# Optimization experiments

Hardware: AMD Instinct MI355X
Metric: run time of the kernel (lower is better)

The kernel has to match this reference:

```python
"""Hybrid bidirectional encoder trunk: DEPTH post-norm (DeepNorm) layers. Each layer is one mixer
sub-layer with three parallel token-mixer branches fed by ONE combined input projection of the
residual stream:
  A: 2-D neighbourhood attention over the (ROWS x GRID_W) token grid, window min(8,ROWS) x 16,
     clamped at the borders, learned per-head relative-position bias over the 2-D offset;
  B: multi-head latent attention (low-rank q / kv compression, decoupled rotary key);
  C: differential attention (difference of two softmax maps, learned lambda, per-head RMSNorm).
Every branch is multiplied by its own SiLU gate path, projected to D_MODEL, the three are merged by
per-channel sigmoid gates computed from the input, then one output projection, then
x <- LayerNorm(alpha * x + sublayer(x)).

Inputs: x (BATCH, SEQ, D_MODEL) float32 and per-layer parameters stacked on a leading DEPTH axis.
Output: (BATCH, SEQ, D_MODEL).
"""
import math
import jax, jax.numpy as jnp
from jax import lax
import numpy as np

D_MODEL = 4096
BATCH = 4
SEQ = 4096
DEPTH = 2

GRID_W = 64
HEAD_DIM = 128
ROPE_THETA = 10000.0
Q_BLOCK = 128
LN_EPS = 1e-5
RMS_EPS = 1e-6

NA_HEADS = 8
NA_WIN_ROWS = 8
NA_WIN_COLS = 16
WIDTH_A = NA_HEADS * HEAD_DIM

MLA_HEADS = 8
MLA_Q_RANK = 1536
MLA_KV_RANK = 512
MLA_NOPE = 128
MLA_ROPE = 64
MLA_V = 128
WIDTH_B = MLA_HEADS * MLA_V

DIFF_HEADS = 8
DIFF_QK = 64
DIFF_V = 2 * DIFF_QK
WIDTH_C = DIFF_HEADS * DIFF_V

N_BRANCH = 3
DEEPNORM_ALPHA = (2.0 * DEPTH) ** 0.25
DEEPNORM_BETA = (8.0 * DEPTH) ** -0.25

IN_SPLITS = (
    WIDTH_A, WIDTH_A, WIDTH_A, WIDTH_A,
    MLA_Q_RANK, MLA_KV_RANK, MLA_ROPE, WIDTH_B,
    DIFF_HEADS * 2 * DIFF_QK, DIFF_HEADS * 2 * DIFF_QK, WIDTH_C, WIDTH_C,
    N_BRANCH * D_MODEL,
)
IN_WIDTH = sum(IN_SPLITS)


def _layer_norm(x, g, b):
    xf = x.astype(jnp.float32)
    mu = jnp.mean(xf, axis=-1, keepdims=True)
    var = jnp.mean(jnp.square(xf - mu), axis=-1, keepdims=True)
    return ((xf - mu) * lax.rsqrt(var + LN_EPS) * g + b).astype(x.dtype)


def _rms_norm(x, g):
    xf = x.astype(jnp.float32)
    return (xf * lax.rsqrt(jnp.mean(xf * xf, axis=-1, keepdims=True) + RMS_EPS) * g).astype(x.dtype)


def _rope(x, pos):
    d = x.shape[-1]
    half = d // 2
    inv_freq = ROPE_THETA ** (-jnp.arange(half, dtype=jnp.float32) * 2.0 / d)
    ang = pos.astype(jnp.float32)[:, None] * inv_freq[None, :]
    cos = jnp.cos(ang)[None, :, None, :]
    sin = jnp.sin(ang)[None, :, None, :]
    x1 = x[..., :half].astype(jnp.float32)
    x2 = x[..., half:].astype(jnp.float32)
    return jnp.concatenate([x1 * cos - x2 * sin, x2 * cos + x1 * sin], axis=-1).astype(x.dtype)


def _split_cols(h):
    points = np.cumsum(np.array(IN_SPLITS))[:-1].tolist()
    return jnp.split(h, points, axis=-1)


def _to_blocks(t):
    b, s = t.shape[0], t.shape[1]
    t = t.reshape((b, s // Q_BLOCK, Q_BLOCK) + t.shape[2:])
    return jnp.moveaxis(t, 1, 0)


def _from_blocks(t):
    t = jnp.moveaxis(t, 0, 1)
    return t.reshape((t.shape[0], t.shape[1] * t.shape[2]) + t.shape[3:])


def _dense_attention(q, k, v, scale):
    def one_block(qb):
        sc = jnp.einsum('bqhd,bkhd->bhqk', qb, k, preferred_element_type=jnp.float32) * scale
        p = jax.nn.softmax(sc, axis=-1)
        return jnp.einsum('bhqk,bkhd->bqhd', p.astype(v.dtype), v)
    return _from_blocks(lax.map(one_block, _to_blocks(q)))


def _diff_attention(q1, k1, q2, k2, v, lam, scale):
    def one_block(qs):
        q1b, q2b = qs
        p1 = jax.nn.softmax(jnp.einsum('bqhd,bkhd->bhqk', q1b, k1, preferred_element_type=jnp.float32) * scale, axis=-1)
        p2 = jax.nn.softmax(jnp.einsum('bqhd,bkhd->bhqk', q2b, k2, preferred_element_type=jnp.float32) * scale, axis=-1)
        p = (p1 - lam * p2).astype(v.dtype)
        return jnp.einsum('bhqk,bkhd->bqhd', p, v)
    return _from_blocks(lax.map(one_block, (_to_blocks(q1), _to_blocks(q2))))


def _neighbourhood_attention(q, k, v, rpb):
    b, s, h, d = q.shape
    rows = s // GRID_W
    kh = min(NA_WIN_ROWS, rows)
    kw = NA_WIN_COLS
    qg = q.reshape(b, rows, GRID_W, h, d)
    kg = k.reshape(b, rows, GRID_W, h, d)
    vg = v.reshape(b, rows, GRID_W, h, d)
    r = jnp.arange(rows)
    row_start = jnp.clip(r - kh // 2, 0, rows - kh)
    row_idx = row_start[:, None] + jnp.arange(kh)[None, :]
    k_rows = kg[:, row_idx]
    v_rows = vg[:, row_idx]
    c = jnp.arange(GRID_W)
    col_start = jnp.clip(c - kw // 2, 0, GRID_W - kw)
    col_in = (c[None, :] >= col_start[:, None]) & (c[None, :] < col_start[:, None] + kw)
    dr = row_idx - r[:, None] + (NA_WIN_ROWS - 1)
    dc = jnp.clip(c[None, :] - c[:, None] + (kw - 1), 0, 2 * kw - 2)
    bias = rpb[:, dr[:, None, :, None], dc[None, :, None, :]]
    sc = jnp.einsum('brqhd,brikhd->bhrqik', qg, k_rows, preferred_element_type=jnp.float32) * (d ** -0.5)
    sc = sc + bias[None].astype(jnp.float32)
    sc = jnp.where(col_in[:, None, :], sc, -jnp.inf)
    p = jax.nn.softmax(sc.reshape(b, h, rows, GRID_W, kh * GRID_W), axis=-1)
    p = p.reshape(b, h, rows, GRID_W, kh, GRID_W).astype(v.dtype)
    out = jnp.einsum('bhrqik,brikhd->brqhd', p, v_rows)
    return out.reshape(b, s, h, d)


def _hybrid_layer(x, layer_idx, w_in, w_uq, q_norm, w_ukv, kv_norm, na_rpb,
                  lam_q1, lam_k1, lam_q2, lam_k2, diff_subln,
                  w_o_a, w_o_b, w_o_c, b_merge, w_out, ln_g, ln_b):
    b, s, _ = x.shape
    pos = jnp.arange(s)
    h = jnp.einsum('bsd,dn->bsn', x, w_in)
    (a_q, a_k, a_v, a_gate,
     b_cq, b_ckv, b_krope, b_gate,
     c_q, c_k, c_v, c_gate,
     merge_logits) = _split_cols(h)

    ya = _neighbourhood_attention(a_q.reshape(b, s, NA_HEADS, HEAD_DIM),
                                  a_k.reshape(b, s, NA_HEADS, HEAD_DIM),
                                  a_v.reshape(b, s, NA_HEADS, HEAD_DIM), na_rpb)
    ya = ya.reshape(b, s, WIDTH_A) * jax.nn.silu(a_gate)

    cq = _rms_norm(b_cq, q_norm)
    qb = jnp.einsum('bsr,rn->bsn', cq, w_uq).reshape(b, s, MLA_HEADS, MLA_NOPE + MLA_ROPE)
    qb = jnp.concatenate([qb[..., :MLA_NOPE], _rope(qb[..., MLA_NOPE:], pos)], axis=-1)
    ckv = _rms_norm(b_ckv, kv_norm)
    kv = jnp.einsum('bsr,rn->bsn', ckv, w_ukv).reshape(b, s, MLA_HEADS, MLA_NOPE + MLA_V)
    k_nope, vb = kv[..., :MLA_NOPE], kv[..., MLA_NOPE:]
    k_rope = _rope(b_krope.reshape(b, s, 1, MLA_ROPE), pos)
    kb = jnp.concatenate([k_nope, jnp.broadcast_to(k_rope, (b, s, MLA_HEADS, MLA_ROPE))], axis=-1)
    yb = _dense_attention(qb, kb, vb, (MLA_NOPE + MLA_ROPE) ** -0.5)
    yb = yb.reshape(b, s, WIDTH_B) * jax.nn.silu(b_gate)

    qc = _rope(c_q.reshape(b, s, DIFF_HEADS * 2, DIFF_QK), pos).reshape(b, s, DIFF_HEADS, 2, DIFF_QK)
    kc = _rope(c_k.reshape(b, s, DIFF_HEADS * 2, DIFF_QK), pos).reshape(b, s, DIFF_HEADS, 2, DIFF_QK)
    vc = c_v.reshape(b, s, DIFF_HEADS, DIFF_V)
    lam_init = 0.8 - 0.6 * math.exp(-0.3 * layer_idx)
    lam = (jnp.exp(jnp.sum(lam_q1.astype(jnp.float32) * lam_k1.astype(jnp.float32)))
           - jnp.exp(jnp.sum(lam_q2.astype(jnp.float32) * lam_k2.astype(jnp.float32))) + lam_init)
    yc = _diff_attention(qc[:, :, :, 0], kc[:, :, :, 0], qc[:, :, :, 1], kc[:, :, :, 1], vc, lam, DIFF_QK ** -0.5)
    yc = _rms_norm(yc, diff_subln) * (1.0 - lam_init)
    yc = yc.reshape(b, s, WIDTH_C) * jax.nn.silu(c_gate)

    g = jax.nn.sigmoid(merge_logits + b_merge).reshape(b, s, N_BRANCH, D_MODEL)
    merged = (g[:, :, 0] * jnp.einsum('bsw,wd->bsd', ya, w_o_a)
              + g[:, :, 1] * jnp.einsum('bsw,wd->bsd', yb, w_o_b)
              + g[:, :, 2] * jnp.einsum('bsw,wd->bsd', yc, w_o_c))
    y = jnp.einsum('bsd,de->bse', merged, w_out)

    return _layer_norm(DEEPNORM_ALPHA * x + y, ln_g, ln_b)


def setup_inputs(seed: int = 0) -> dict:
    key = jax.random.key(seed)
    ks = jax.random.split(key, 20)
    f32 = jnp.float32

    def nrm(k, shape, scale):
        return jax.random.normal(k, shape, f32) * scale

    return {
        "x": nrm(ks[0], (BATCH, SEQ, D_MODEL), 1.0),
        "w_in": nrm(ks[1], (DEPTH, D_MODEL, IN_WIDTH), D_MODEL ** -0.5),
        "w_uq": nrm(ks[2], (DEPTH, MLA_Q_RANK, MLA_HEADS * (MLA_NOPE + MLA_ROPE)), MLA_Q_RANK ** -0.5),
        "q_norm": 1.0 + nrm(ks[3], (DEPTH, MLA_Q_RANK), 0.02),
        "w_ukv": nrm(ks[4], (DEPTH, MLA_KV_RANK, MLA_HEADS * (MLA_NOPE + MLA_V)), MLA_KV_RANK ** -0.5),
        "kv_norm": 1.0 + nrm(ks[5], (DEPTH, MLA_KV_RANK), 0.02),
        "na_rpb": nrm(ks[6], (DEPTH, NA_HEADS, 2 * NA_WIN_ROWS - 1, 2 * NA_WIN_COLS - 1), 0.05),
        "lam_q1": nrm(ks[7], (DEPTH, DIFF_QK), 0.1),
        "lam_k1": nrm(ks[8], (DEPTH, DIFF_QK), 0.1),
        "lam_q2": nrm(ks[9], (DEPTH, DIFF_QK), 0.1),
        "lam_k2": nrm(ks[10], (DEPTH, DIFF_QK), 0.1),
        "diff_subln": 1.0 + nrm(ks[11], (DEPTH, DIFF_V), 0.02),
        "w_o_a": nrm(ks[12], (DEPTH, WIDTH_A, D_MODEL), WIDTH_A ** -0.5 * DEEPNORM_BETA),
        "w_o_b": nrm(ks[13], (DEPTH, WIDTH_B, D_MODEL), WIDTH_B ** -0.5 * DEEPNORM_BETA),
        "w_o_c": nrm(ks[14], (DEPTH, WIDTH_C, D_MODEL), WIDTH_C ** -0.5 * DEEPNORM_BETA),
        "b_merge": nrm(ks[15], (DEPTH, N_BRANCH * D_MODEL), 0.02),
        "w_out": nrm(ks[16], (DEPTH, D_MODEL, D_MODEL), D_MODEL ** -0.5 * DEEPNORM_BETA),
        "ln_g": 1.0 + nrm(ks[17], (DEPTH, D_MODEL), 0.02),
        "ln_b": nrm(ks[18], (DEPTH, D_MODEL), 0.02),
    }


def reference(x, w_in, w_uq, q_norm, w_ukv, kv_norm, na_rpb, lam_q1, lam_k1, lam_q2, lam_k2,
              diff_subln, w_o_a, w_o_b, w_o_c, b_merge, w_out, ln_g, ln_b):
    for l in range(DEPTH):
        x = _hybrid_layer(x, l, w_in[l], w_uq[l], q_norm[l], w_ukv[l], kv_norm[l], na_rpb[l],
                          lam_q1[l], lam_k1[l], lam_q2[l], lam_k2[l], diff_subln[l],
                          w_o_a[l], w_o_b[l], w_o_c[l], b_merge[l], w_out[l], ln_g[l], ln_b[l])
    return x
```

## Files before the change

kernel.hip:

```cpp
#include <hip/hip_runtime.h>
#include <cstdio>
#include <cstdint>
#ifndef MK_ONE_LAUNCH
#define MK_ONE_LAUNCH 1
#endif
namespace pg8 {
#define PG8_LAS __attribute__((address_space(3)))
typedef unsigned short bf16_t;
typedef short bf16x8 __attribute__((ext_vector_type(8)));
typedef float f32x4 __attribute__((ext_vector_type(4)));
typedef unsigned u32x4 __attribute__((ext_vector_type(4)));
constexpr int BM = 256, BK = 64, HALF = 128, HTB = HALF * BK * 2  , STAGE_BYTES = 8 * HTB, NXCD = 8, WGM = 8;

__host__ __device__ __forceinline__ int lds_byte(int r, int c) { const int st = (r >> 4) * 2 + (c >> 5), rr = r & 15, cc = c & 31, ob = rr * 64 + cc * 2; return st * 1024 + (ob ^ (((ob >> 9) & 1) << 5)); }
__host__ __device__ __forceinline__ void stage_rc(int b, int& R, int& C) { const int st = b / 1024, sb = b % 1024, swz = sb ^ (((sb >> 9) & 1) << 5); R = (st >> 1) * 16 + swz / 64; C = (st & 1) * 32 + (swz % 64) / 2; }
__host__ __device__ __forceinline__ int perm32(int rho) { const int n = rho >> 4, i = rho & 15; return 8 * (i >> 2) + 4 * n + (i & 3); }

struct Unit { int pm, pn; };
struct Gemm { const bf16_t* A; const bf16_t* Bt; int M, N, K; };

struct StaticOrder {
    int nM, nN, nwg, G, c;
    __host__ __device__ void init(int M, int N, int G_, int c_) { nM = M / BM; nN = N / BM; nwg = nM * nN; G = G_; c = c_; }
    __host__ __device__ bool next(int i, Unit& u) const {
        const long L = (long)i * G + c; if (L >= nwg) return false;
        int wgid = (int)L; { const int q = nwg / NXCD, r = nwg % NXCD, xcd = wgid % NXCD, off = wgid / NXCD; wgid = (xcd < r ? xcd * (q + 1) : r * (q + 1) + (xcd - r) * q) + off; }
        const int nig = WGM * nN, gid = wgid / nig, fm = gid * WGM, gsz = (nM - fm) < WGM ? (nM - fm) : WGM;
        u.pm = fm + ((wgid % nig) % gsz); u.pn = (wgid % nig) / gsz; return true;
    }
    __device__ __forceinline__ void a_ready(const Unit&) const {}
    __device__ __forceinline__ void done(const Unit&) const {}
};

__device__ __forceinline__ unsigned cvt_pk_bf16(float lo, float hi) { unsigned r; asm volatile("v_cvt_pk_bf16_f32 %0, %1, %2" : "=v"(r) : "v"(lo), "v"(hi)); return r; }
typedef float f32x2 __attribute__((ext_vector_type(2)));
__device__ __forceinline__ f32x2 gelu_pk(f32x2 v) {
    const f32x2 av = __builtin_elementwise_abs(v), d = av * 0.2316418882f + 1.0f;
    f32x2 t; t.x = __builtin_amdgcn_rcpf(d.x); t.y = __builtin_amdgcn_rcpf(d.y);
    f32x2 q = t * 0.5307027145f + (-0.7265760135f); q = q * t + 0.7107068705f; q = q * t + (-0.142248368f); q = q * t + 0.127414796f; q = q * t;
    const f32x2 s = (v * v) * (-0.72134752044f);
    f32x2 e; e.x = __builtin_amdgcn_exp2f(s.x); e.y = __builtin_amdgcn_exp2f(s.y);
    const f32x2 m = v * (q * e), r = v - m;
    f32x2 o; o.x = v.x < 0.f ? m.x : r.x; o.y = v.y < 0.f ? m.y : r.y; return o;
}

template <int ACT  > struct EpiBf16 {
    static constexpr bool PERM = true, AFTER_DRAIN = false; static_assert(ACT == 0 || ACT == 1, "EpiBf16: ACT is 0 (none) or 1 (gelu_pk)");
    bf16_t* O; int ldc; const float* bias; int split_cols; size_t split_stride; float scale0;
    __device__ __forceinline__ void operator()(const f32x4 (&acc)[2][2][4][2], const Unit& u, int wr, int wc, int fr, int fq) const {
        const int row0 = u.pm * BM + wr * 64 + fr; int colt = u.pn * BM; bf16_t* base = O;
        float sc = 1.f; if (split_cols) { const int t = colt / split_cols; base += (size_t)t * split_stride; colt -= t * split_cols; if (t == 0) sc = scale0; }
        const int col0 = colt + wc * 32 + 8 * fq, bcol0 = u.pn * BM + wc * 32 + 8 * fq;
        f32x4 bv[2][2];
#pragma unroll
        for (int bj = 0; bj < 2; ++bj)
#pragma unroll
            for (int n = 0; n < 2; ++n) bv[bj][n] = bias ? *(const f32x4*)(bias + bcol0 + bj * HALF + 4 * n) : (f32x4){0.f, 0.f, 0.f, 0.f};
#pragma unroll
        for (int ai = 0; ai < 2; ++ai)
#pragma unroll
            for (int m = 0; m < 4; ++m) { bf16_t* rowp = base + (size_t)(row0 + ai * HALF + m * 16) * ldc + col0;
#pragma unroll
                for (int bj = 0; bj < 2; ++bj) { f32x4 v0 = acc[ai][bj][m][0] + bv[bj][0], v1 = acc[ai][bj][m][1] + bv[bj][1];
                    if (ACT == 1) { f32x2 a = gelu_pk((f32x2){v0[0], v0[1]}), b = gelu_pk((f32x2){v0[2], v0[3]}), c = gelu_pk((f32x2){v1[0], v1[1]}), d = gelu_pk((f32x2){v1[2], v1[3]});
                        v0 = (f32x4){a.x, a.y, b.x, b.y}; v1 = (f32x4){c.x, c.y, d.x, d.y}; }
                    v0 = v0 * sc; v1 = v1 * sc; u32x4 w; w.x = cvt_pk_bf16(v0[0], v0[1]); w.y = cvt_pk_bf16(v0[2], v0[3]); w.z = cvt_pk_bf16(v1[0], v1[1]); w.w = cvt_pk_bf16(v1[2], v1[3]);
                    *(u32x4*)(rowp + bj * HALF) = w; } }
    }
};
typedef unsigned u32x2 __attribute__((ext_vector_type(2)));
__device__ __forceinline__ float sigm(float x) { return __builtin_amdgcn_rcpf(1.f + __builtin_amdgcn_exp2f(-1.4426950408889634f * x)); }
__device__ __forceinline__ f32x4 silu4(f32x4 v) { f32x4 o; o[0] = v[0] * sigm(v[0]); o[1] = v[1] * sigm(v[1]); o[2] = v[2] * sigm(v[2]); o[3] = v[3] * sigm(v[3]); return o; }
__device__ __forceinline__ f32x4 sigm4(f32x4 v) { f32x4 o; o[0] = sigm(v[0]); o[1] = sigm(v[1]); o[2] = sigm(v[2]); o[3] = sigm(v[3]); return o; }
__device__ __forceinline__ u32x4 pack8(f32x4 v0, f32x4 v1) { u32x4 w; w.x = cvt_pk_bf16(v0[0], v0[1]); w.y = cvt_pk_bf16(v0[2], v0[3]); w.z = cvt_pk_bf16(v1[0], v1[1]); w.w = cvt_pk_bf16(v1[2], v1[3]); return w; }
__device__ __forceinline__ u32x2 pack4(f32x4 v) { u32x2 w; w.x = cvt_pk_bf16(v[0], v[1]); w.y = cvt_pk_bf16(v[2], v[3]); return w; }
__device__ __forceinline__ f32x4 bf_lo4(u32x4 w) { f32x4 o; o[0] = __uint_as_float(w.x << 16); o[1] = __uint_as_float(w.x & 0xffff0000u); o[2] = __uint_as_float(w.y << 16); o[3] = __uint_as_float(w.y & 0xffff0000u); return o; }
__device__ __forceinline__ f32x4 bf_hi4(u32x4 w) { f32x4 o; o[0] = __uint_as_float(w.z << 16); o[1] = __uint_as_float(w.z & 0xffff0000u); o[2] = __uint_as_float(w.w << 16); o[3] = __uint_as_float(w.w & 0xffff0000u); return o; }
constexpr int TOK = 16384;
struct EpiH {
    static constexpr bool PERM = true, AFTER_DRAIN = false;
    bf16_t *AQKV, *AG, *CQB, *CKVB, *BG, *CQ, *CK, *CV, *CG, *GATE, *KB; float* part; const float* bmerge; const float* cosT; const float* sinT;
    __device__ __forceinline__ void operator()(const f32x4 (&acc)[2][2][4][2], const Unit& u, int wr, int wc, int fr, int fq) const {
        const int pn = u.pn; const int row0 = u.pm * BM + wr * 64 + fr;
        if (pn >= 28 && pn < 36) {
            bf16_t* dst = (pn < 32) ? CQ : CK; const int colt = ((pn - 28) & 3) * 256; const int i0 = 4 * (4 * (wc & 1) + fq);
#pragma unroll
            for (int ai = 0; ai < 2; ++ai)
#pragma unroll
                for (int m = 0; m < 4; ++m) { const int row = row0 + ai * HALF + m * 16; const int pos = row & 4095;
                    const f32x4 cs = *(const f32x4*)(cosT + pos * 32 + i0), sn = *(const f32x4*)(sinT + pos * 32 + i0);
#pragma unroll
                    for (int bj = 0; bj < 2; ++bj) { const f32x4 x1 = acc[ai][bj][m][0], x2 = acc[ai][bj][m][1]; const f32x4 o1 = x1 * cs - x2 * sn, o2 = x2 * cs + x1 * sn;
                        bf16_t* p = dst + (size_t)row * 1024 + colt + 64 * (2 * bj + (wc >> 1)) + i0; *(u32x2*)p = pack4(o1); *(u32x2*)(p + 32) = pack4(o2); } }
            return; }
        if (pn == 92) {
            if (wc < 2) { const int i0 = 4 * (4 * (wc & 1) + fq);
#pragma unroll
                for (int ai = 0; ai < 2; ++ai)
#pragma unroll
                    for (int m = 0; m < 4; ++m) { const int row = row0 + ai * HALF + m * 16; const int pos = row & 4095;
                        const f32x4 cs = *(const f32x4*)(cosT + pos * 32 + i0), sn = *(const f32x4*)(sinT + pos * 32 + i0);
                        const f32x4 x1 = acc[ai][0][m][0], x2 = acc[ai][0][m][1]; const u32x2 w1 = pack4(x1 * cs - x2 * sn), w2 = pack4(x2 * cs + x1 * sn);
                        bf16_t* p = KB + (size_t)row * 1536 + 128 + i0;
#pragma unroll
                        for (int h = 0; h < 8; ++h) { *(u32x2*)(p + h * 192) = w1; *(u32x2*)(p + h * 192 + 32) = w2; } } }
            return; }
        bf16_t* dst; int ldc, colt, mode;
        if (pn < 12)      { mode = 0; dst = AQKV + (size_t)(pn >> 2) * TOK * 1024; ldc = 1024; colt = (pn & 3) * 256; }
        else if (pn < 16) { mode = 1; dst = AG; ldc = 1024; colt = (pn - 12) * 256; }
        else if (pn < 22) { mode = 4; dst = CQB; ldc = 1536; colt = (pn - 16) * 256; }
        else if (pn < 24) { mode = 4; dst = CKVB; ldc = 512; colt = (pn - 22) * 256; }
        else if (pn < 28) { mode = 1; dst = BG; ldc = 1024; colt = (pn - 24) * 256; }
        else if (pn < 40) { mode = 0; dst = CV; ldc = 1024; colt = (pn - 36) * 256; }
        else if (pn < 44) { mode = 1; dst = CG; ldc = 1024; colt = (pn - 40) * 256; }
        else              { mode = 3; dst = GATE; ldc = 12288; colt = (pn - 44) * 256; }
        const int col0 = colt + wc * 32 + 8 * fq;
        f32x4 bv[2][2];
#pragma unroll
        for (int bj = 0; bj < 2; ++bj)
#pragma unroll
            for (int n = 0; n < 2; ++n) bv[bj][n] = (mode == 3) ? *(const f32x4*)(bmerge + col0 + bj * HALF + 4 * n) : (f32x4){0.f, 0.f, 0.f, 0.f};
#pragma unroll
        for (int ai = 0; ai < 2; ++ai)
#pragma unroll
            for (int m = 0; m < 4; ++m) { const int row = row0 + ai * HALF + m * 16; bf16_t* rowp = dst + (size_t)row * ldc + col0; float ss = 0.f;
#pragma unroll
                for (int bj = 0; bj < 2; ++bj) { f32x4 v0 = acc[ai][bj][m][0], v1 = acc[ai][bj][m][1];
                    if (mode == 1) { v0 = silu4(v0); v1 = silu4(v1); }
                    if (mode == 3) { v0 = sigm4(v0 + bv[bj][0]); v1 = sigm4(v1 + bv[bj][1]); }
                    if (mode == 4) { const f32x4 q0 = v0 * v0, q1 = v1 * v1; ss += ((q0[0] + q0[1]) + (q0[2] + q0[3])) + ((q1[0] + q1[1]) + (q1[2] + q1[3])); }
                    *(u32x4*)(rowp + bj * HALF) = pack8(v0, v1); }
                if (mode == 4) { ss += __shfl_xor(ss, 16); ss += __shfl_xor(ss, 32); if (fq == 0) part[(size_t)row * 32 + (pn - 16) * 4 + wc] = ss; } }
    }
};
struct EpiQ {
    static constexpr bool PERM = true, AFTER_DRAIN = false;
    bf16_t* QB; const float* part; const float* cosT; const float* sinT;
    __device__ __forceinline__ void operator()(const f32x4 (&acc)[2][2][4][2], const Unit& u, int wr, int wc, int fr, int fq) const {
        const int pn = u.pn; const int row0 = u.pm * BM + wr * 64 + fr; const int i0 = 4 * (4 * (wc & 1) + fq);
#pragma unroll
        for (int ai = 0; ai < 2; ++ai)
#pragma unroll
            for (int m = 0; m < 4; ++m) { const int row = row0 + ai * HALF + m * 16; const f32x4* pp = (const f32x4*)(part + (size_t)row * 32); float s = 0.f;
#pragma unroll
                for (int t = 0; t < 6; ++t) { const f32x4 q = pp[t]; s += (q[0] + q[1]) + (q[2] + q[3]); }
                const float rs = rsqrtf(s * (1.0f / 1536.0f) + 1e-6f);
                if (pn < 4) {
#pragma unroll
                    for (int bj = 0; bj < 2; ++bj) *(u32x4*)(QB + (size_t)row * 1536 + (2 * pn + bj) * 192 + wc * 32 + 8 * fq) = pack8(acc[ai][bj][m][0] * rs, acc[ai][bj][m][1] * rs);
                } else { const int pos = row & 4095; const f32x4 cs = *(const f32x4*)(cosT + pos * 32 + i0), sn = *(const f32x4*)(sinT + pos * 32 + i0);
#pragma unroll
                    for (int bj = 0; bj < 2; ++bj) { const f32x4 x1 = acc[ai][bj][m][0] * rs, x2 = acc[ai][bj][m][1] * rs; const int head = 4 * (pn - 4) + 2 * bj + (wc >> 1);
                        bf16_t* p = QB + (size_t)row * 1536 + head * 192 + 128 + i0; *(u32x2*)p = pack4(x1 * cs - x2 * sn); *(u32x2*)(p + 32) = pack4(x2 * cs + x1 * sn); } } }
    }
};
struct EpiKV {
    static constexpr bool PERM = true, AFTER_DRAIN = false;
    bf16_t* KB; bf16_t* VB; const float* part;
    __device__ __forceinline__ void operator()(const f32x4 (&acc)[2][2][4][2], const Unit& u, int wr, int wc, int fr, int fq) const {
        const int pn = u.pn; const int row0 = u.pm * BM + wr * 64 + fr;
#pragma unroll
        for (int ai = 0; ai < 2; ++ai)
#pragma unroll
            for (int m = 0; m < 4; ++m) { const int row = row0 + ai * HALF + m * 16; const f32x4* pp = (const f32x4*)(part + (size_t)row * 32 + 24); const f32x4 a = pp[0], b = pp[1];
                const float rs = rsqrtf((((a[0] + a[1]) + (a[2] + a[3])) + ((b[0] + b[1]) + (b[2] + b[3]))) * (1.0f / 512.0f) + 1e-6f);
                *(u32x4*)(KB + (size_t)row * 1536 + pn * 192 + wc * 32 + 8 * fq) = pack8(acc[ai][0][m][0] * rs, acc[ai][0][m][1] * rs);
                *(u32x4*)(VB + (size_t)row * 1024 + pn * 128 + wc * 32 + 8 * fq) = pack8(acc[ai][1][m][0] * rs, acc[ai][1][m][1] * rs); }
    }
};
struct EpiMerge {
    static constexpr bool PERM = true, AFTER_DRAIN = false;
    const bf16_t* GATE; float* MF; bf16_t* MBF;
    __device__ __forceinline__ void operator()(const f32x4 (&acc)[2][2][4][2], const Unit& u, int wr, int wc, int fr, int fq) const {
        const int seg = u.pm >> 6, pm = u.pm & 63, pn = u.pn & 15; const int row0 = pm * BM + wr * 64 + fr, col0 = pn * BM + wc * 32 + 8 * fq;
#pragma unroll
        for (int ai = 0; ai < 2; ++ai)
#pragma unroll
            for (int m = 0; m < 4; ++m) { const int row = row0 + ai * HALF + m * 16;
#pragma unroll
                for (int bj = 0; bj < 2; ++bj) { const int c = col0 + bj * HALF; const u32x4 g = *(const u32x4*)(GATE + (size_t)row * 12288 + seg * 4096 + c);
                    f32x4 v0 = acc[ai][bj][m][0] * bf_lo4(g), v1 = acc[ai][bj][m][1] * bf_hi4(g); float* mp = MF + (size_t)row * 4096 + c;
                    if (seg > 0) { v0 += *(const f32x4*)mp; v1 += *(const f32x4*)(mp + 4); }
                    if (seg < 2) { *(f32x4*)mp = v0; *(f32x4*)(mp + 4) = v1; } else *(u32x4*)(MBF + (size_t)row * 4096 + c) = pack8(v0, v1); } }
    }
};
struct EpiZ {
    static constexpr bool PERM = true, AFTER_DRAIN = false;
    const float* X; float* Z; float alpha;
    __device__ __forceinline__ void operator()(const f32x4 (&acc)[2][2][4][2], const Unit& u, int wr, int wc, int fr, int fq) const {
        const int row0 = u.pm * BM + wr * 64 + fr, col0 = u.pn * BM + wc * 32 + 8 * fq;
#pragma unroll
        for (int ai = 0; ai < 2; ++ai)
#pragma unroll
            for (int m = 0; m < 4; ++m) { const size_t ro = (size_t)(row0 + ai * HALF + m * 16) * 4096 + col0;
#pragma unroll
                for (int bj = 0; bj < 2; ++bj) { const float* xp = X + ro + bj * HALF; float* zp = Z + ro + bj * HALF;
                    *(f32x4*)zp = *(const f32x4*)xp * alpha + acc[ai][bj][m][0]; *(f32x4*)(zp + 4) = *(const f32x4*)(xp + 4) * alpha + acc[ai][bj][m][1]; } }
    }
};
struct MergeOrder {
    StaticOrder b;
    __device__ __forceinline__ bool next(int i, Unit& u) const { Unit t; if (!b.next(i / 3, t)) return false; const int seg = i % 3; u.pm = seg * 64 + t.pm; u.pn = seg * 16 + t.pn; return true; }
    __device__ __forceinline__ void a_ready(const Unit&) const {}
    __device__ __forceinline__ void done(const Unit&) const {}
};
struct ListOrder {
    int nN, first, stride, cnt;
    __device__ __forceinline__ bool next(int i, Unit& u) const { if (i >= cnt) return false; const int L = first + i * stride; u.pm = L / nN; u.pn = L % nN; return true; }
    __device__ __forceinline__ void a_ready(const Unit&) const {}
    __device__ __forceinline__ void done(const Unit&) const {}
};
template <class Epi, class Sched, bool ALIGN_EPI = false, bool SP2 = false>
__device__ __forceinline__ void gemm_phase(PG8_LAS unsigned char* lds, const Gemm g, const Sched& S, const Epi& E) {
    int tid_ = threadIdx.x; asm volatile("" : "+v"(tid_));
    const int tid = tid_, wid = __builtin_amdgcn_readfirstlane(tid >> 6), lane = tid & 63, wr = wid >> 2, wc = wid & 3, fr = lane & 15, fq = lane >> 4;
    const int K = g.K, nt = K / BK;
    unsigned voffA[2], voffB[2];
#pragma unroll
    for (int i = 0; i < 2; ++i) { int R, C; stage_rc(tid * 16 + i * 8192, R, C); const int Rb = Epi::PERM ? ((R & ~31) + perm32(R & 31)) : R;
        voffA[i] = (unsigned)(R * K + C) * 2u; voffB[i] = (unsigned)(Rb * K + C) * 2u; }
    const size_t kstep = (size_t)(BK * 2);
    const size_t hstep = (size_t)HALF * K * 2;
    const size_t tstep = 2 * hstep;
    const unsigned ldsw = (unsigned)wid * 1024u;
    const int aoff = lds_byte(wr * 64 + fr, fq * 8), boff = lds_byte(wc * 32 + fr, fq * 8);
#define PG8_SA(b, h) (((b) * 2 + (h)) * HTB)
#define PG8_SB(b, h) ((4 + (b) * 2 + (h)) * HTB)
#define PG8_STAGE(bufoff, gbase, voff) do { _Pragma("unroll") for (int _i = 0; _i < 2; ++_i) \
        __builtin_amdgcn_global_load_lds((const unsigned*)((const char*)(gbase) + (voff)[_i]), (PG8_LAS unsigned*)(lds + (bufoff) + ldsw + _i * 8192), 16, 0, 0); } while (0)
#define PG8_LDA(dst, b, h) do { _Pragma("unroll") for (int m = 0; m < 4; ++m) _Pragma("unroll") for (int k = 0; k < 2; ++k) dst[m][k] = *(const PG8_LAS bf16x8*)(lds + PG8_SA(b, h) + aoff + m * 2048 + k * 1024); } while (0)
#define PG8_LDB(dst, b, h) do { _Pragma("unroll") for (int n = 0; n < 2; ++n) _Pragma("unroll") for (int k = 0; k < 2; ++k) dst[n][k] = *(const PG8_LAS bf16x8*)(lds + PG8_SB(b, h) + boff + n * 2048 + k * 1024); } while (0)
#define PG8_MMA(ai, bj, At, Bt) do { __builtin_amdgcn_s_setprio(1); _Pragma("unroll") for (int m = 0; m < 4; ++m) _Pragma("unroll") for (int n = 0; n < 2; ++n) _Pragma("unroll") for (int k = 0; k < 2; ++k) \
        acc[ai][bj][m][n] = __builtin_amdgcn_mfma_f32_16x16x32_bf16(Bt[n][k], At[m][k], acc[ai][bj][m][n], 0, 0, 0); __builtin_amdgcn_s_setprio(0); } while (0)
#define PG8_WAIT_V(n) asm volatile("s_waitcnt vmcnt(" #n ")" ::: "memory")
#define PG8_WAIT_L(n) asm volatile("s_waitcnt lgkmcnt(" #n ")" ::: "memory")
#define PG8_BAR __builtin_amdgcn_s_barrier()
#define PG8_SCHED __builtin_amdgcn_sched_barrier(0)
    Unit cur, nxt; int ui = 0;
    if (!S.next(0, cur)) return;
    f32x4 acc[2][2][4][2];
#pragma unroll
    for (int a = 0; a < 2; ++a)
#pragma unroll
        for (int b = 0; b < 2; ++b)
#pragma unroll
            for (int m = 0; m < 4; ++m)
#pragma unroll
                for (int n = 0; n < 2; ++n) acc[a][b][m][n] = (f32x4){0.f, 0.f, 0.f, 0.f};
    bf16x8 At[4][2], B0[2][2], B1[2][2];
    const char* cA = (const char*)g.A + (size_t)cur.pm * tstep; const char* cB = (const char*)g.Bt + (size_t)cur.pn * tstep;
    S.a_ready(cur);
    if constexpr (SP2) {
        PG8_STAGE(PG8_SB(0, 0), cB, voffB); PG8_STAGE(PG8_SB(0, 1), cB + hstep, voffB); PG8_STAGE(PG8_SA(0, 0), cA, voffA); PG8_STAGE(PG8_SA(0, 1), cA + hstep, voffA);
        if (wr == 1) PG8_BAR;
        PG8_WAIT_V(2); PG8_BAR;
        PG8_STAGE(PG8_SB(1, 0), cB + kstep, voffB); PG8_STAGE(PG8_SA(1, 0), cA + kstep, voffA); PG8_STAGE(PG8_SB(1, 1), cB + hstep + kstep, voffB);
        PG8_WAIT_V(6); PG8_BAR;
    } else {
        PG8_STAGE(PG8_SB(0, 0), cB, voffB); PG8_STAGE(PG8_SA(0, 0), cA, voffA); PG8_STAGE(PG8_SB(0, 1), cB + hstep, voffB); PG8_STAGE(PG8_SA(0, 1), cA + hstep, voffA);
        if (wr == 1) PG8_BAR;
        PG8_WAIT_V(4); PG8_BAR;
        PG8_STAGE(PG8_SB(1, 0), cB + kstep, voffB); PG8_STAGE(PG8_SA(1, 0), cA + kstep, voffA); PG8_STAGE(PG8_SB(1, 1), cB + hstep + kstep, voffB);
        PG8_WAIT_V(6); PG8_BAR;
    }
    for (;;) {
        const bool has_next = S.next(ui + 1, nxt);
        const char* nA = has_next ? (const char*)g.A + (size_t)nxt.pm * tstep : cA; const char* nB = has_next ? (const char*)g.Bt + (size_t)nxt.pn * tstep : cB;
        for (int t = 0; t < nt; t += 2) {
            const bool last = (t == nt - 2);
            const char* a1 = cA + (size_t)(t + 1) * kstep;
            const char* a2 = last ? nA : cA + (size_t)(t + 2) * kstep; const char* b2 = last ? nB : cB + (size_t)(t + 2) * kstep;
            const char* a3 = a2 + kstep; const char* b3 = b2 + kstep;
            if (last && has_next) S.a_ready(nxt);
            if constexpr (SP2) {
            PG8_LDB(B0, 0, 0); PG8_LDB(B1, 0, 1); PG8_SCHED; PG8_LDA(At, 0, 0); PG8_STAGE(PG8_SA(1, 1), a1 + hstep, voffA);
            PG8_WAIT_V(8); PG8_WAIT_L(0); PG8_BAR; PG8_MMA(0, 0, At, B0); PG8_MMA(0, 1, At, B1); PG8_BAR; PG8_SCHED;
            PG8_LDA(At, 0, 1); PG8_STAGE(PG8_SB(0, 0), b2, voffB); PG8_STAGE(PG8_SB(0, 1), b2 + hstep, voffB); PG8_STAGE(PG8_SA(0, 0), a2, voffA);
            PG8_WAIT_V(8); PG8_WAIT_L(0); PG8_BAR; PG8_MMA(1, 0, At, B0); PG8_MMA(1, 1, At, B1); PG8_BAR; PG8_SCHED;
            PG8_LDB(B0, 1, 0); PG8_LDB(B1, 1, 1); PG8_SCHED; PG8_LDA(At, 1, 0); PG8_STAGE(PG8_SA(0, 1), a2 + hstep, voffA);
            PG8_WAIT_V(8); PG8_WAIT_L(0); PG8_BAR; PG8_MMA(0, 0, At, B0); PG8_MMA(0, 1, At, B1); PG8_BAR; PG8_SCHED;
            PG8_LDA(At, 1, 1); PG8_STAGE(PG8_SB(1, 0), b3, voffB); PG8_STAGE(PG8_SB(1, 1), b3 + hstep, voffB); PG8_STAGE(PG8_SA(1, 0), a3, voffA);
            PG8_WAIT_V(8); PG8_WAIT_L(0); PG8_BAR; PG8_MMA(1, 0, At, B0); PG8_MMA(1, 1, At, B1); PG8_BAR; PG8_SCHED;
            } else {
            PG8_LDB(B0, 0, 0); PG8_SCHED; PG8_LDA(At, 0, 0); PG8_STAGE(PG8_SA(1, 1), a1 + hstep, voffA);
            PG8_WAIT_L(8); PG8_BAR; PG8_WAIT_L(0); PG8_MMA(0, 0, At, B0); PG8_BAR; PG8_SCHED;
            PG8_LDB(B1, 0, 1); PG8_STAGE(PG8_SB(0, 0), b2, voffB);
            PG8_BAR; PG8_WAIT_L(0); PG8_MMA(0, 1, At, B1); PG8_BAR;
            PG8_LDA(At, 0, 1); PG8_STAGE(PG8_SA(0, 0), a2, voffA);
            PG8_BAR; PG8_WAIT_L(0); PG8_MMA(1, 0, At, B0); PG8_BAR; PG8_SCHED;
            PG8_STAGE(PG8_SB(0, 1), b2 + hstep, voffB);
            PG8_WAIT_V(6); PG8_BAR; PG8_MMA(1, 1, At, B1); PG8_BAR;
            PG8_LDB(B0, 1, 0); PG8_SCHED; PG8_LDA(At, 1, 0); PG8_STAGE(PG8_SA(0, 1), a2 + hstep, voffA);
            PG8_WAIT_L(8); PG8_BAR; PG8_WAIT_L(0); PG8_MMA(0, 0, At, B0); PG8_BAR; PG8_SCHED;
            PG8_LDB(B1, 1, 1); PG8_STAGE(PG8_SB(1, 0), b3, voffB);
            PG8_BAR; PG8_WAIT_L(0); PG8_MMA(0, 1, At, B1); PG8_BAR;
            PG8_LDA(At, 1, 1); PG8_STAGE(PG8_SA(1, 0), a3, voffA);
            PG8_BAR; PG8_WAIT_L(0); PG8_MMA(1, 0, At, B0); PG8_BAR; PG8_SCHED;
            PG8_STAGE(PG8_SB(1, 1), b3 + hstep, voffB);
            PG8_WAIT_V(6); PG8_BAR; PG8_MMA(1, 1, At, B1); PG8_BAR;
            }
        }
        if constexpr (ALIGN_EPI) { if (wr == 0) PG8_BAR; }
        if constexpr (!Epi::AFTER_DRAIN) { E(acc, cur, wr, wc, fr, fq); S.done(cur); }
        if (!has_next) break;
#pragma unroll
        for (int a = 0; a < 2; ++a)
#pragma unroll
            for (int b = 0; b < 2; ++b)
#pragma unroll
                for (int m = 0; m < 4; ++m)
#pragma unroll
                    for (int n = 0; n < 2; ++n) acc[a][b][m][n] = (f32x4){0.f, 0.f, 0.f, 0.f};
        cur = nxt; cA = nA; cB = nB; ++ui;
        if constexpr (ALIGN_EPI) { if (wr == 1) PG8_BAR; }
    }
    PG8_WAIT_V(0);
    if constexpr (!ALIGN_EPI) { if (wr == 0) PG8_BAR; }
    PG8_BAR;
    if constexpr (Epi::AFTER_DRAIN) { E.fused(acc, cur, wr, wc, fr, fq, lds, wid, lane); S.done(cur); }
#undef PG8_SA
#undef PG8_SB
#undef PG8_STAGE
#undef PG8_LDA
#undef PG8_LDB
#undef PG8_MMA
#undef PG8_WAIT_V
#undef PG8_WAIT_L
#undef PG8_BAR
#undef PG8_SCHED
}
}
namespace att {
#define ALAS __attribute__((address_space(3)))
typedef unsigned short bf16_t;
typedef short bf16x8 __attribute__((ext_vector_type(8)));
typedef short s16x4 __attribute__((ext_vector_type(4)));
typedef float f32x16 __attribute__((ext_vector_type(16)));
typedef unsigned u32x4 __attribute__((ext_vector_type(4)));
#define ASBAR() __builtin_amdgcn_sched_barrier(0)
__device__ __forceinline__ int crow(int r, int hi) { return (r & 3) + 8 * (r >> 2) + 4 * hi; }
__device__ __forceinline__ unsigned cvtpk(float lo, float hi) { unsigned r; asm volatile("v_cvt_pk_bf16_f32 %0, %1, %2" : "=v"(r) : "v"(lo), "v"(hi)); return r; }
struct PolNA   { static constexpr float SCALE = 0.08838834764831845f; };
struct PolMLA  { static constexpr float SCALE = 0.07216878364870323f; };
struct PolDiff { static constexpr float SCALE = 0.125f; };
constexpr float ATHR = 8.f;
template <class P> __device__ __forceinline__ void partialSM(f32x16& p0, f32x16& p1, float& m_reg, float& mn, float& alpha) {
  constexpr float C = P::SCALE * 1.4426950408889634f;
  float pmax = p0[0];
#pragma unroll
  for (int r = 1; r < 16; ++r) pmax = fmaxf(pmax, p0[r]);
#pragma unroll
  for (int r = 0; r < 16; ++r) pmax = fmaxf(pmax, p1[r]);
  { auto rr = __builtin_amdgcn_permlane32_swap(__float_as_uint(pmax), __float_as_uint(pmax), false, false);
    pmax = fmaxf(__uint_as_float(rr[0]), __uint_as_float(rr[1])); }
  if (__builtin_expect(__all(pmax - m_reg <= ATHR / P::SCALE), 1)) { mn = m_reg; alpha = 1.f; }
  else { mn = fmaxf(m_reg, pmax); alpha = __builtin_amdgcn_exp2f((m_reg - mn) * C); m_reg = mn; }
  const float mnC = -mn * C;
#pragma unroll
  for (int r = 0; r < 16; ++r) p0[r] = fmaf(p0[r], C, mnC);
#pragma unroll
  for (int r = 0; r < 16; ++r) p1[r] = fmaf(p1[r], C, mnC);
#pragma unroll
  for (int r = 0; r < 16; ++r) p0[r] = __builtin_amdgcn_exp2f(p0[r]);
}
__device__ __forceinline__ void finishSM(f32x16& p0, f32x16& p1, float alpha, float& l_reg, bf16x8& pa0, bf16x8& pa1, bf16x8& pa2, bf16x8& pa3) {
#pragma unroll
  for (int r = 0; r < 16; ++r) p1[r] = __builtin_amdgcn_exp2f(p1[r]);
  float ps = 0;
#pragma unroll
  for (int r = 0; r < 16; ++r) ps += p0[r];
#pragma unroll
  for (int r = 0; r < 16; ++r) ps += p1[r];
  { auto rr = __builtin_amdgcn_permlane32_swap(__float_as_uint(ps), __float_as_uint(ps), false, false);
    ps = __uint_as_float(rr[0]) + __uint_as_float(rr[1]); }
  l_reg = l_reg * alpha + ps;
#define APK4(P, BASE, OUT) do { unsigned a0 = cvtpk(P[BASE + 0], P[BASE + 1]), a1 = cvtpk(P[BASE + 2], P[BASE + 3]);   \
    unsigned b0 = cvtpk(P[BASE + 4], P[BASE + 5]), b1 = cvtpk(P[BASE + 6], P[BASE + 7]);                              \
    auto r0 = __builtin_amdgcn_permlane32_swap(a0, b0, false, false); auto r1 = __builtin_amdgcn_permlane32_swap(a1, b1, false, false); \
    u32x4 w = {r0[0], r1[0], r0[1], r1[1]}; OUT = __builtin_bit_cast(bf16x8, w); } while (0)
  APK4(p0, 0, pa0); APK4(p0, 8, pa1); APK4(p1, 0, pa2); APK4(p1, 8, pa3);
#undef APK4
}
template <int KW, int ND0, int NDL> __device__ __forceinline__ void qkt(f32x16& p0, f32x16& p1, const ALAS char* Ks, const bf16x8 (&qr)[ND0 > 0 ? ND0 : 1], const ALAS char* QL_, int r32, int hi, int kcb0) {
  p0 = f32x16{}; p1 = f32x16{}; const ALAS char* QL = QL_;
  const int swz = (r32 & 7) << 4; const ALAS char* k0 = Ks + r32 * (KW * 2); const ALAS char* k1 = Ks + (32 + r32) * (KW * 2);
#pragma unroll
  for (int d0 = 0; d0 < ND0; ++d0) { const int cb = (kcb0 + d0 * 32 + hi * 16) ^ swz;
    const bf16x8 b0 = *(const ALAS bf16x8*)(k0 + cb); const bf16x8 b1 = *(const ALAS bf16x8*)(k1 + cb);
    p0 = __builtin_amdgcn_mfma_f32_32x32x16_bf16(b0, qr[d0], p0, 0, 0, 0);
    p1 = __builtin_amdgcn_mfma_f32_32x32x16_bf16(b1, qr[d0], p1, 0, 0, 0); }
  if (NDL > 0) asm volatile("" : "+v"(QL));
#pragma unroll
  for (int d0 = ND0; d0 < ND0 + NDL; ++d0) { const int cb = (kcb0 + d0 * 32 + hi * 16) ^ swz;
    const bf16x8 b0 = *(const ALAS bf16x8*)(k0 + cb); const bf16x8 b1 = *(const ALAS bf16x8*)(k1 + cb); const bf16x8 q = *(const ALAS bf16x8*)(QL + (d0 - ND0) * 1024);
    p0 = __builtin_amdgcn_mfma_f32_32x32x16_bf16(b0, q, p0, 0, 0, 0);
    p1 = __builtin_amdgcn_mfma_f32_32x32x16_bf16(b1, q, p1, 0, 0, 0); }
}
__device__ __forceinline__ int v_st(int k, int c) { const int kk = (k & ~0xC) | ((k & 4) << 1) | ((k & 8) >> 1); return ((kk >> 3) * 4 + (c >> 5)) * 512 + ((kk & 7) * 32 + (c & 31)) * 2; }
__device__ __forceinline__ int v_rd_base(int lane) { return ((lane & 3) << 3) | (((lane >> 2) & 3) << 6) | (((lane >> 4) & 1) << 5) | (((lane >> 5) & 1) << 8); }
constexpr int v_rd_off(int d0, int ks, int half) { return d0 * 512 + ks * 4096 + half * 2048; }
template <int OFF> __device__ __forceinline__ s16x4 tr_read(int vb) { s16x4 r; asm volatile("ds_read_b64_tr_b16 %0, %1 offset:%2" : "=&v"(r) : "v"(vb), "i"(OFF) : "memory"); return r; }
template <int D0> __device__ __forceinline__ void pv_one(f32x16& od, int vb, bf16x8 pa0, bf16x8 pa1, bf16x8 pa2, bf16x8 pa3) {
  const s16x4 l0 = tr_read<v_rd_off(D0, 0, 0)>(vb), h0 = tr_read<v_rd_off(D0, 0, 1)>(vb), l1 = tr_read<v_rd_off(D0, 1, 0)>(vb), h1 = tr_read<v_rd_off(D0, 1, 1)>(vb);
  const s16x4 l2 = tr_read<v_rd_off(D0, 2, 0)>(vb), h2 = tr_read<v_rd_off(D0, 2, 1)>(vb), l3 = tr_read<v_rd_off(D0, 3, 0)>(vb), h3 = tr_read<v_rd_off(D0, 3, 1)>(vb);
  asm volatile("s_waitcnt lgkmcnt(0)" ::: "memory"); ASBAR();
#define APK(L, H) (bf16x8){L[0], L[1], L[2], L[3], H[0], H[1], H[2], H[3]}
  od = __builtin_amdgcn_mfma_f32_32x32x16_bf16(pa0, APK(l0, h0), od, 0, 0, 0);
  od = __builtin_amdgcn_mfma_f32_32x32x16_bf16(pa1, APK(l1, h1), od, 0, 0, 0);
  od = __builtin_amdgcn_mfma_f32_32x32x16_bf16(pa2, APK(l2, h2), od, 0, 0, 0);
  od = __builtin_amdgcn_mfma_f32_32x32x16_bf16(pa3, APK(l3, h3), od, 0, 0, 0);
#undef APK
}
__device__ __forceinline__ void pv_d0(f32x16 (&o)[4], int vb, bf16x8 pa0, bf16x8 pa1, bf16x8 pa2, bf16x8 pa3) {
  pv_one<0>(o[0], vb, pa0, pa1, pa2, pa3); pv_one<1>(o[1], vb, pa0, pa1, pa2, pa3); pv_one<2>(o[2], vb, pa0, pa1, pa2, pa3); pv_one<3>(o[3], vb, pa0, pa1, pa2, pa3);
}
struct NoHook { __device__ __forceinline__ void operator()(f32x16&, f32x16&, int) const {} };
template <int KW, int NDL> struct Geo { static constexpr int SHM_V = 16384, SHM_K = 64 * KW * 2, OFF_K = 2 * SHM_V, OFF_WS = OFF_K + 2 * SHM_K, OFF_Q = OFF_WS + 8 * 256, BYTES = OFF_Q + 8 * NDL * 1024; };
template <int KW, int ND0, int NDL, class P, class Hook>
__device__ __forceinline__ void attn_core(const bf16_t* __restrict__ Qw, const bf16_t* __restrict__ Kh, const bf16_t* __restrict__ Vh, const int ldk, const int ldv,
                                          const int kcb0, const int NT, ALAS char* lds, const Hook& hook, f32x16 (&o)[4]) {
  typedef Geo<KW, NDL> G; constexpr int KROWB = KW * 2, KCH = KW / 8, KPT = (64 * KCH) / 512;
  int tid_ = threadIdx.x; asm volatile("" : "+v"(tid_));
  const int tid = tid_, wid = tid >> 6, lane = tid & 63, r32 = lane & 31, hi = lane >> 5;
  ALAS char* V_lds = lds; ALAS char* K_lds = lds + G::OFF_K;
  ALAS float* wsf = (ALAS float*)(lds + G::OFF_WS) + wid * 64; ALAS float* li_l = wsf; ALAS float* al_l = wsf + 32;
  float m_reg = -1e30f, l_reg = 0.f;
#pragma unroll
  for (int d = 0; d < 4; ++d) o[d] = f32x16{};
  bf16x8 qr[ND0 > 0 ? ND0 : 1]; ALAS char* QL = lds + G::OFF_Q + (wid * NDL * 64 + lane) * 16;
#pragma unroll
  for (int d0 = 0; d0 < ND0; ++d0) qr[d0] = *(const bf16x8*)(Qw + d0 * 16);
#pragma unroll
  for (int d0 = 0; d0 < NDL; ++d0) *(ALAS bf16x8*)(QL + d0 * 1024) = *(const bf16x8*)(Qw + (ND0 + d0) * 16);
  const int sr = tid >> 4, sc = (tid & 15) * 8, vst0 = v_st(sr, sc), vst1 = v_st(32 + sr, sc);
  int kgo[KPT], klo[KPT];
#pragma unroll
  for (int i = 0; i < KPT; ++i) { const int id = tid + i * 512, row = id / KCH, ch = id % KCH; kgo[i] = row * ldk + ch * 8; klo[i] = row * KROWB + ((ch * 16) ^ ((row & 7) << 4)); }
  const int vb0 = (int)(unsigned)(size_t)V_lds + v_rd_base(lane);
  bf16x8 vs0, vs1, ks[KPT];
#define A_SLOAD(k0) do { vs0 = *(const bf16x8*)(Vh + (long)((k0) + sr) * ldv + sc); vs1 = *(const bf16x8*)(Vh + (long)((k0) + 32 + sr) * ldv + sc); \
    _Pragma("unroll") for (int _i = 0; _i < KPT; ++_i) ks[_i] = *(const bf16x8*)(Kh + (long)(k0) * ldk + kgo[_i]); } while (0)
#define A_SWRITE(b) do { *(ALAS bf16x8*)(V_lds + (b) * G::SHM_V + vst0) = vs0; *(ALAS bf16x8*)(V_lds + (b) * G::SHM_V + vst1) = vs1; \
    _Pragma("unroll") for (int _i = 0; _i < KPT; ++_i) *(ALAS bf16x8*)(K_lds + (b) * G::SHM_K + klo[_i]) = ks[_i]; } while (0)
#define A_SWAIT() asm volatile("s_waitcnt vmcnt(0)" ::: "memory")
#define A_RESC(a) do { if (__any((a) < 1.f)) { if (hi == 0) al_l[r32] = (a); asm volatile("s_waitcnt lgkmcnt(0)" ::: "memory"); \
    _Pragma("unroll") for (int _r = 0; _r < 16; ++_r) { const float _s = al_l[crow(_r, hi)]; _Pragma("unroll") for (int _d = 0; _d < 4; ++_d) o[_d][_r] *= _s; } } } while (0)
  f32x16 pA0, pA1, pB0, pB1; float mnA, mnB, alA, alB; bf16x8 pa0, pa1, pa2, pa3;
  A_SLOAD(0); A_SWAIT(); A_SWRITE(0); __syncthreads();
  qkt<KW, ND0, NDL>(pA0, pA1, K_lds, qr, QL, r32, hi, kcb0); hook(pA0, pA1, 0); partialSM<P>(pA0, pA1, m_reg, mnA, alA);
  A_SLOAD(64); A_SWAIT(); A_SWRITE(1); __syncthreads();
  for (int j = 1; j + 1 < NT; j += 2) {
    ASBAR(); qkt<KW, ND0, NDL>(pB0, pB1, K_lds + G::SHM_K, qr, QL, r32, hi, kcb0); hook(pB0, pB1, j);
    finishSM(pA0, pA1, alA, l_reg, pa0, pa1, pa2, pa3); ASBAR();
    A_SLOAD((j + 1) * 64); ASBAR();
    pv_d0(o, vb0, pa0, pa1, pa2, pa3); partialSM<P>(pB0, pB1, m_reg, mnB, alB);
    __syncthreads(); A_SWAIT(); A_SWRITE(0);
    A_RESC(alB); __syncthreads();
    ASBAR(); qkt<KW, ND0, NDL>(pA0, pA1, K_lds, qr, QL, r32, hi, kcb0); hook(pA0, pA1, j + 1);
    finishSM(pB0, pB1, alB, l_reg, pa0, pa1, pa2, pa3); ASBAR();
    A_SLOAD((j + 2) * 64); ASBAR();
    pv_d0(o, vb0 + G::SHM_V, pa0, pa1, pa2, pa3); partialSM<P>(pA0, pA1, m_reg, mnA, alA);
    __syncthreads(); A_SWAIT(); A_SWRITE(1);
    A_RESC(alA); __syncthreads();
  }
  ASBAR(); qkt<KW, ND0, NDL>(pB0, pB1, K_lds + G::SHM_K, qr, QL, r32, hi, kcb0); hook(pB0, pB1, NT - 1);
  finishSM(pA0, pA1, alA, l_reg, pa0, pa1, pa2, pa3); ASBAR();
  pv_d0(o, vb0, pa0, pa1, pa2, pa3); partialSM<P>(pB0, pB1, m_reg, mnB, alB);
  __syncthreads(); A_RESC(alB);
  finishSM(pB0, pB1, alB, l_reg, pa0, pa1, pa2, pa3); ASBAR();
  pv_d0(o, vb0 + G::SHM_V, pa0, pa1, pa2, pa3);
  if (hi == 0) li_l[r32] = l_reg; asm volatile("s_waitcnt lgkmcnt(0)" ::: "memory");
#pragma unroll
  for (int r = 0; r < 16; ++r) { const float s = __builtin_amdgcn_rcpf(li_l[crow(r, hi)]);
#pragma unroll
    for (int d = 0; d < 4; ++d) o[d][r] *= s; }
#undef A_SLOAD
#undef A_SWRITE
#undef A_SWAIT
#undef A_RESC
}
template <int KW, int ND0, int NDL, class P, class Hook>
__device__ __forceinline__ void attn_core_simple(const bf16_t* __restrict__ Qw, const bf16_t* __restrict__ Kh, const bf16_t* __restrict__ Vh, const int ldk, const int ldv,
                                                 const int kcb0, const int NT, ALAS char* lds, const Hook& hook, f32x16 (&o)[4]) {
  typedef Geo<KW, NDL> G; constexpr int KROWB = KW * 2, KCH = KW / 8, KPT = (64 * KCH) / 512;
  int tid_ = threadIdx.x; asm volatile("" : "+v"(tid_));
  const int tid = tid_, wid = tid >> 6, lane = tid & 63, r32 = lane & 31, hi = lane >> 5;
  ALAS char* V_lds = lds; ALAS char* K_lds = lds + G::OFF_K;
  ALAS float* wsf = (ALAS float*)(lds + G::OFF_WS) + wid * 64; ALAS float* li_l = wsf; ALAS float* al_l = wsf + 32;
  float m_reg = -1e30f, l_reg = 0.f;
#pragma unroll
  for (int d = 0; d < 4; ++d) o[d] = f32x16{};
  bf16x8 qr[ND0 > 0 ? ND0 : 1]; ALAS char* QL = lds + G::OFF_Q + (wid * NDL * 64 + lane) * 16;
#pragma unroll
  for (int d0 = 0; d0 < ND0; ++d0) qr[d0] = *(const bf16x8*)(Qw + d0 * 16);
#pragma unroll
  for (int d0 = 0; d0 < NDL; ++d0) *(ALAS bf16x8*)(QL + d0 * 1024) = *(const bf16x8*)(Qw + (ND0 + d0) * 16);
  const int sr = tid >> 4, sc = (tid & 15) * 8, vst0 = v_st(sr, sc), vst1 = v_st(32 + sr, sc);
  int kgo[KPT], klo[KPT];
#pragma unroll
  for (int i = 0; i < KPT; ++i) { const int id = tid + i * 512, row = id / KCH, ch = id % KCH; kgo[i] = row * ldk + ch * 8; klo[i] = row * KROWB + ((ch * 16) ^ ((row & 7) << 4)); }
  const int vb0 = (int)(unsigned)(size_t)V_lds + v_rd_base(lane);
  bf16x8 vs0, vs1, ks[KPT];
#define A_SLOAD(k0) do { vs0 = *(const bf16x8*)(Vh + (long)((k0) + sr) * ldv + sc); vs1 = *(const bf16x8*)(Vh + (long)((k0) + 32 + sr) * ldv + sc); \
    _Pragma("unroll") for (int _i = 0; _i < KPT; ++_i) ks[_i] = *(const bf16x8*)(Kh + (long)(k0) * ldk + kgo[_i]); } while (0)
#define A_SWRITE(b) do { *(ALAS bf16x8*)(V_lds + (b) * G::SHM_V + vst0) = vs0; *(ALAS bf16x8*)(V_lds + (b) * G::SHM_V + vst1) = vs1; \
    _Pragma("unroll") for (int _i = 0; _i < KPT; ++_i) *(ALAS bf16x8*)(K_lds + (b) * G::SHM_K + klo[_i]) = ks[_i]; } while (0)
  f32x16 p0, p1; float mn, al; bf16x8 pa0, pa1, pa2, pa3;
  A_SLOAD(0); asm volatile("s_waitcnt vmcnt(0)" ::: "memory"); A_SWRITE(0); __syncthreads();
  for (int j = 0; j < NT; ++j) {
    const int b = j & 1;
    if (j + 1 < NT) A_SLOAD((j + 1) * 64);
    ASBAR(); qkt<KW, ND0, NDL>(p0, p1, K_lds + b * G::SHM_K, qr, QL, r32, hi, kcb0); hook(p0, p1, j);
    partialSM<P>(p0, p1, m_reg, mn, al);
    if (__any(al < 1.f)) { if (hi == 0) al_l[r32] = al; asm volatile("s_waitcnt lgkmcnt(0)" ::: "memory");
#pragma unroll
      for (int r = 0; r < 16; ++r) { const float sa = al_l[crow(r, hi)];
#pragma unroll
        for (int d = 0; d < 4; ++d) o[d][r] *= sa; } }
    finishSM(p0, p1, al, l_reg, pa0, pa1, pa2, pa3); ASBAR();
    pv_d0(o, vb0 + b * G::SHM_V, pa0, pa1, pa2, pa3);
    if (j + 1 < NT) { asm volatile("s_waitcnt vmcnt(0)" ::: "memory"); A_SWRITE(b ^ 1); }
    __syncthreads();
  }
  if (hi == 0) li_l[r32] = l_reg; asm volatile("s_waitcnt lgkmcnt(0)" ::: "memory");
#pragma unroll
  for (int r = 0; r < 16; ++r) { const float s = __builtin_amdgcn_rcpf(li_l[crow(r, hi)]);
#pragma unroll
    for (int d = 0; d < 4; ++d) o[d][r] *= s; }
#undef A_SLOAD
#undef A_SWRITE
}
}
constexpr int BATCH = 4, SEQ = 4096, DM = 4096, DEPTH = 2, M = BATCH * SEQ;
constexpr int NIN = 23616, NINP = 23808;
constexpr float LN_EPS = 1e-5f;
constexpr float DN_ALPHA = 1.4142135623730951f;
static_assert(M == pg8::TOK, "token count");
constexpr size_t MiB = 1u << 20;
constexpr size_t WS_CTL = 0, CTL_ZERO_BYTES = 1 * MiB;
constexpr size_t WS_ROPE = WS_CTL + CTL_ZERO_BYTES;
constexpr size_t WS_PART = WS_ROPE + 1 * MiB;
constexpr size_t SZ_WIN = (size_t)NINP * DM * 2, SZ_WUQ = (size_t)1536 * 1536 * 2, SZ_WUKV = (size_t)2048 * 512 * 2, SZ_WO = (size_t)3 * 4096 * 1024 * 2, SZ_WOUT = (size_t)4096 * 4096 * 2;
constexpr size_t WS_WIN = WS_PART + 2 * MiB;
constexpr size_t WS_WUQ = WS_WIN + DEPTH * SZ_WIN;
constexpr size_t WS_WUKV = WS_WUQ + DEPTH * SZ_WUQ;
constexpr size_t WS_WO = WS_WUKV + DEPTH * SZ_WUKV;
constexpr size_t WS_WOUT = WS_WO + DEPTH * SZ_WO;
constexpr size_t SZ_T1K = (size_t)M * 1024 * 2;
constexpr size_t WS_XBF = WS_WOUT + DEPTH * SZ_WOUT;
constexpr size_t WS_X1 = WS_XBF + (size_t)M * DM * 2;
constexpr size_t WS_AQKV = WS_X1 + (size_t)M * DM * 4;
constexpr size_t WS_AG = WS_AQKV + 3 * SZ_T1K;
constexpr size_t WS_CQB = WS_AG + SZ_T1K;
constexpr size_t WS_CKVB = WS_CQB + (size_t)M * 1536 * 2;
constexpr size_t WS_BG = WS_CKVB + (size_t)M * 512 * 2;
constexpr size_t WS_CQ = WS_BG + SZ_T1K, WS_CK = WS_CQ + SZ_T1K, WS_CV = WS_CK + SZ_T1K, WS_CG = WS_CV + SZ_T1K;
constexpr size_t WS_GATE = WS_CG + SZ_T1K;
constexpr size_t WS_QB = WS_GATE + (size_t)M * 12288 * 2;
constexpr size_t WS_KB = WS_QB + (size_t)M * 1536 * 2;
constexpr size_t WS_VB = WS_KB + (size_t)M * 1536 * 2;
constexpr size_t WS_Y3 = WS_VB + SZ_T1K;
constexpr size_t WS_MF = WS_Y3 + 3 * SZ_T1K;
constexpr size_t WS_MBF = WS_MF + (size_t)M * DM * 4;
constexpr size_t WS_END = WS_MBF + (size_t)M * DM * 2;
static_assert(WS_WIN % 256 == 0 && WS_XBF % 256 == 0 && WS_END < (size_t)3000 * MiB, "d_ws map");
constexpr int CW_TMO = 0, CW_CODE = 1;
constexpr int CW_BAR = 4096;
constexpr int NWAVES = 8;
constexpr int RING_OFF = 0, RING_BYTES = 139264;
constexpr int LDSCTL_OFF = RING_BYTES, MISC_OFF = LDSCTL_OFF + 320;
constexpr int LDS_BYTES = 147456;
static_assert(MISC_OFF + 128 <= LDS_BYTES, "LDS map");
constexpr int NA_TAB_OFF = 132 * 1024;
constexpr int DIFF_X_OFF = 68 * 1024;
static_assert(att::Geo<128, 0>::BYTES <= DIFF_X_OFF && DIFF_X_OFF + 65536 <= NA_TAB_OFF && att::Geo<128, 8>::BYTES <= NA_TAB_OFF && NA_TAB_OFF + 2048 <= RING_BYTES && att::Geo<192, 4>::BYTES <= RING_BYTES, "attention LDS");

#define GAS __attribute__((address_space(1)))
#define LAS __attribute__((address_space(3)))
typedef unsigned short bf16;
typedef unsigned v4u __attribute__((ext_vector_type(4)));
typedef float f32x4 __attribute__((ext_vector_type(4)));
typedef GAS unsigned gu32;
#define RLX_AGENT __ATOMIC_RELAXED, __HIP_MEMORY_SCOPE_AGENT
#define LDS_WAIT() asm volatile("s_waitcnt lgkmcnt(0)" ::: "memory")
#define VM_WAIT() asm volatile("s_waitcnt vmcnt(0)" ::: "memory")
__device__ __forceinline__ unsigned f2bf(float f) { unsigned u = __builtin_bit_cast(unsigned, f); return (u + 0x7fffu + ((u >> 16) & 1u)) >> 16; }
__device__ __forceinline__ unsigned pk2(float lo, float hi) { return f2bf(lo) | (f2bf(hi) << 16); }
__device__ __forceinline__ float bf2f(unsigned short b) { return __uint_as_float(((unsigned)b) << 16); }
#define XB_TMO      128
#define XB_XCNT(j)  (256  + 64 * (j))
#define XB_XSUB(j)  (1280 + 64 * (j))
#define XB_XGEN(j)  (2304 + 64 * (j))
#define XB_TOP      3328
#define XB_TOPGEN   3392
#define XCD_BAR_WORDS 3456
#define XB_SPIN_CAP (1u << 18)

__device__ __forceinline__ unsigned xb_ld(unsigned* p)              { return __hip_atomic_load(p, __ATOMIC_RELAXED, __HIP_MEMORY_SCOPE_AGENT); }
__device__ __forceinline__ unsigned xb_add(unsigned* p, unsigned v) { return __hip_atomic_fetch_add(p, v, __ATOMIC_RELAXED, __HIP_MEMORY_SCOPE_AGENT); }
__device__ __forceinline__ unsigned xb_xcc_id() { return (unsigned)__builtin_amdgcn_s_getreg((3 << 11) | 20) & 0xFu; }
#define XB_SPIN(cond, bar) do { unsigned _sp = 0; while (cond) { __builtin_amdgcn_s_sleep(1); \
    if ((++_sp & 255u) == 0u) { if (xb_ld(&(bar)[XB_TMO])) break; if (_sp > XB_SPIN_CAP) { atomicAdd(&(bar)[XB_TMO], 1u); break; } } } } while (0)

struct XcdBarrier {
    unsigned* bar; unsigned x;
    volatile LAS unsigned* st;
};

__device__ __forceinline__ XcdBarrier xcd_barrier_post(unsigned* bar, volatile LAS unsigned* st) {
    XcdBarrier b; b.bar = bar; b.x = xb_xcc_id(); b.st = st;
    if (threadIdx.x == 0) (void)xb_add(&bar[XB_XCNT(b.x)], 1u);
    return b;
}
__device__ __forceinline__ void xcd_barrier_complete(unsigned* bar, unsigned x, unsigned& nloc, unsigned& nx) {
    const unsigned G = gridDim.x * gridDim.y * gridDim.z;
    unsigned sum, cnt, mine, sp = 0u;
    for (;;) {
        sum = 0u; cnt = 0u; mine = 0u;
#pragma unroll
        for (unsigned j = 0; j < 16; ++j) { const unsigned c = xb_ld(&bar[XB_XCNT(j)]); sum += c; cnt += (c > 0u) ? 1u : 0u; mine = (j == x) ? c : mine; }
        if (sum == G) break;
        __builtin_amdgcn_s_sleep(1);
        if ((++sp & 255u) == 0u) { if (xb_ld(&bar[XB_TMO])) break; if (sp > XB_SPIN_CAP) { atomicAdd(&bar[XB_TMO], 1u); break; } }
    }
    nloc = mine > 0u ? mine : 1u; nx = cnt > 0u ? cnt : 1u;
}

__device__ __forceinline__ void xcd_barrier(const XcdBarrier& b) {
    asm volatile("s_waitcnt vmcnt(0)" ::: "memory");
    __syncthreads();
    if (threadIdx.x == 0) {
        unsigned* bar = b.bar;
        __builtin_amdgcn_s_waitcnt(0);
        unsigned nloc = b.st[0], nx = b.st[1];
        if (nloc == 0u) { xcd_barrier_complete(bar, b.x, nloc, nx); b.st[0] = nloc; b.st[1] = nx; }
        const unsigned old = xb_add(&bar[XB_XSUB(b.x)], 1u);
        const unsigned gen = old / nloc;
        if (old + 1u == (gen + 1u) * nloc) {
            __builtin_amdgcn_fence(__ATOMIC_RELEASE, "agent");
            asm volatile("s_waitcnt vmcnt(0)" ::: "memory");
            const unsigned og = xb_add(&bar[XB_TOP], 1u);
            const unsigned tg = og / nx;
            if (og + 1u == (tg + 1u) * nx) xb_add(&bar[XB_TOPGEN], 1u);
            else XB_SPIN(xb_ld(&bar[XB_TOPGEN]) == tg, bar);
            __builtin_amdgcn_fence(__ATOMIC_ACQUIRE, "agent");
            xb_add(&bar[XB_XGEN(b.x)], 1u);
            asm volatile("s_waitcnt vmcnt(0)" ::: "memory");
        } else {
            XB_SPIN(xb_ld(&bar[XB_XGEN(b.x)]) == gen, bar);
            __builtin_amdgcn_fence(__ATOMIC_ACQUIRE, "agent");
            asm volatile("s_waitcnt vmcnt(0)" ::: "memory");
        }
    }
    __syncthreads();
}
__device__ __forceinline__ float wave_sum(float v) {
#pragma unroll
    for (int o = 1; o < 64; o <<= 1) v += __shfl_xor(v, o);
    return v;
}
__device__ __forceinline__ int ropeperm(int o) { const int i = o & 31, s = o >> 5; return 8 * (i >> 2) + 4 * s + (i & 3); }
__device__ __forceinline__ int dst_row(int kind, int n) {
    if (kind == 1) {
        if (n < 6144) return n;
        if (n < 6208) return 23552 + ropeperm(n - 6144);
        if (n < 7232) return n - 64;
        if (n < 9280) { const int r = n - 7232; return 7168 + (r & ~63) + ropeperm(r & 63); }
        return n - 64;
    }
    if (kind == 2) { const int h = n / 192, off = n - h * 192; return off < 128 ? h * 128 + off : 1024 + h * 64 + ropeperm(off - 128); }
    return n;
}
__device__ __forceinline__ void p0_transpose_item(const float* W, int K, int N, bf16* WT, int kind, const float* rs, LAS float* scr, int item, int lane) {
    const int nblk = N / 32, kb = item / nblk, nb = item % nblk, k0 = 64 * kb, n0 = 32 * nb;
#pragma unroll 8
    for (int i = 0; i < 32; ++i) { const int kk = 2 * i + (lane >> 5); float v = W[(size_t)(k0 + kk) * N + n0 + (lane & 31)]; if (rs) v *= rs[k0 + kk]; scr[kk * 33 + (lane & 31)] = v; }
    LDS_WAIT(); asm volatile("" ::: "memory");
    const int c = lane & 7;
#pragma unroll
    for (int j = 0; j < 4; ++j) { const int n = (lane >> 3) + 8 * j; const LAS float* s = scr + (8 * c) * 33 + n;
        v4u o; o.x = pk2(s[0 * 33], s[1 * 33]); o.y = pk2(s[2 * 33], s[3 * 33]); o.z = pk2(s[4 * 33], s[5 * 33]); o.w = pk2(s[6 * 33], s[7 * 33]);
        *(GAS v4u*)(WT + (size_t)dst_row(kind, n0 + n) * K + k0 + 8 * c) = o; }
    LDS_WAIT(); asm volatile("" ::: "memory");
}
__device__ __forceinline__ void sincos_tab(int pos, int i, float& c, float& s) {
    const double invf = exp2(-(double)i * (13.287712379549449 / 32.0));
    const double x = (double)pos * invf; const double kq = rint(x * 0.6366197723675814); const double r = fma(-kq, 1.5707963267948966, x) - kq * 6.123233995736766e-17;
    const double r2 = r * r;
    double sp = -1.0 / 6227020800.0; sp = sp * r2 + 1.0 / 39916800.0; sp = sp * r2 - 1.0 / 362880.0; sp = sp * r2 + 1.0 / 5040.0; sp = sp * r2 - 1.0 / 120.0; sp = sp * r2 + 1.0 / 6.0; sp = r - r * r2 * sp;
    double cp = 1.0 / 479001600.0; cp = cp * r2 - 1.0 / 3628800.0; cp = cp * r2 + 1.0 / 40320.0; cp = cp * r2 - 1.0 / 720.0; cp = cp * r2 + 1.0 / 24.0; cp = cp * r2 - 0.5; cp = 1.0 + r2 * cp;
    const int q = ((int)kq) & 3;
    const double sv = (q == 0) ? sp : (q == 1) ? cp : (q == 2) ? -sp : -cp, cv = (q == 0) ? cp : (q == 1) ? -sp : (q == 2) ? -cp : sp;
    c = (float)cv; s = (float)sv;
}
typedef att::f32x16 f32x16;
__device__ __forceinline__ void store_gated(const f32x16 (&o)[4], const bf16* gate, bf16* y, size_t row0  , int hcol0, int r32, int hi) {
#pragma unroll
    for (int r = 0; r < 16; ++r) { const size_t ro = (row0 + att::crow(r, hi)) * 1024 + hcol0 + r32;
#pragma unroll
        for (int d = 0; d < 4; ++d) y[ro + 32 * d] = (bf16)f2bf(o[d][r] * bf2f(gate[ro + 32 * d])); }
}
struct NaHook {
    const LAS float* tab; int qc_, qrow, kr0, hi; unsigned cmask_;
    __device__ __forceinline__ void operator()(f32x16& p0, f32x16& p1, int j) const {
        const int kr = kr0 + j; int rs = qrow - 4; rs = rs < 0 ? 0 : (rs > 56 ? 56 : rs);
        const bool rowok = (kr >= rs) && (kr < rs + 8);
        const float rowpen = rowok ? 0.f : -__builtin_inff();
        int dr = kr - qrow + 7; dr = max(0, min(dr, 14));
        int qc = qc_; unsigned cmask = cmask_; asm volatile("" : "+v"(qc), "+v"(cmask));
        const LAS float* trow = tab + dr * 31 + (15 - qc);
#pragma unroll
        for (int r = 0; r < 16; ++r) { const int kc = att::crow(r, hi);
            { const int dc = max(qc - 15, min(kc, qc + 15)); const unsigned pen = (((cmask >> r) & 1u) - 1u) & 0xff800000u; p0[r] = (p0[r] + (trow[dc] + rowpen)) + __uint_as_float(pen); }
            { const int dc = max(qc - 15, min(kc + 32, qc + 15)); const unsigned pen = (((cmask >> (16 + r)) & 1u) - 1u) & 0xff800000u; p1[r] = (p1[r] + (trow[dc] + rowpen)) + __uint_as_float(pen); } }
    }
};
__device__ __forceinline__ void na_unit(int u, const bf16* AQ, const bf16* AK, const bf16* AV, const bf16* AG, bf16* YA, const float* rpb  , LAS unsigned char* lds) {
    const int b = u >> 7, h = (u >> 4) & 7, rg = u & 15, r0 = 4 * rg; int kr0 = r0 - 4; kr0 = kr0 < 0 ? 0 : (kr0 > 52 ? 52 : kr0);
    int tid_ = threadIdx.x; asm volatile("" : "+v"(tid_)); const int tid = tid_, wid = tid >> 6, lane = tid & 63, r32 = lane & 31, hi = lane >> 5;
    LAS float* tab = (LAS float*)(lds + NA_TAB_OFF);
    if (tid < 465) tab[tid] = rpb[h * 465 + tid] * (1.0f / att::PolNA::SCALE);
    const size_t tok0 = (size_t)b * SEQ + r0 * 64 + wid * 32;
    const int qc = (wid & 1) * 32 + r32; int cs = qc - 8; cs = cs < 0 ? 0 : (cs > 48 ? 48 : cs); unsigned cmask = 0u;
#pragma unroll
    for (int r = 0; r < 16; ++r) { const int kc = att::crow(r, hi); cmask |= ((unsigned)(kc - cs) < 16u ? 1u : 0u) << r; cmask |= ((unsigned)(kc + 32 - cs) < 16u ? 1u : 0u) << (16 + r); }
    NaHook hook{tab, qc, r0 + (wid >> 1), kr0, hi, cmask};
    const size_t kbase = ((size_t)b * SEQ + kr0 * 64) * 1024 + h * 128;
    f32x16 o[4];
    att::attn_core_simple<128, 0, 8, att::PolNA, NaHook>(AQ + (tok0 + r32) * 1024 + h * 128 + hi * 8, AK + kbase, AV + kbase, 1024, 1024, 0, 12, (LAS char*)lds, hook, o);
    store_gated(o, AG, YA, tok0, h * 128, r32, hi);
}
__device__ __forceinline__ void mla_unit(int u, const bf16* QB, const bf16* KB, const bf16* VB, const bf16* BG, bf16* YB, LAS unsigned char* lds) {
    const int b = u >> 7, h = (u >> 4) & 7, qb = u & 15;
    int tid_ = threadIdx.x; asm volatile("" : "+v"(tid_)); const int tid = tid_, wid = tid >> 6, lane = tid & 63, r32 = lane & 31, hi = lane >> 5;
    const size_t tok0 = (size_t)b * SEQ + qb * 256 + wid * 32;
    f32x16 o[4]; att::NoHook nh;
    att::attn_core_simple<192, 8, 4, att::PolMLA, att::NoHook>(QB + (tok0 + r32) * 1536 + h * 192 + hi * 8, KB + (size_t)b * SEQ * 1536 + h * 192, VB + (size_t)b * SEQ * 1024 + h * 128, 1536, 1024, 0, 64, (LAS char*)lds, nh, o);
    store_gated(o, BG, YB, tok0, h * 128, r32, hi);
}
__device__ __forceinline__ void diff_unit(int u, const bf16* CQ, const bf16* CK, const bf16* CV, const bf16* CG, bf16* YC, const float* subln, float lam, float one_m_lam_init, LAS unsigned char* lds) {
    const int b = u >> 8, h = (u >> 5) & 7, qb = u & 31;
    int tid_ = threadIdx.x; asm volatile("" : "+v"(tid_)); const int tid = tid_, wid = tid >> 6, lane = tid & 63, r32 = lane & 31, hi = lane >> 5, map = wid >> 2, w4 = wid & 3;
    const size_t tok0 = (size_t)b * SEQ + qb * 128 + w4 * 32; const size_t kvb = (size_t)b * SEQ * 1024 + h * 128;
    f32x16 o[4]; att::NoHook nh;
    att::attn_core<128, 4, 0, att::PolDiff, att::NoHook>(CQ + (tok0 + r32) * 1024 + h * 128 + map * 64 + hi * 8, CK + kvb, CV + kvb, 1024, 1024, map * 128, 64, (LAS char*)lds, nh, o);
    LAS float* X = (LAS float*)(lds + DIFF_X_OFF) + w4 * 64 + lane;
    if (map == 1) {
#pragma unroll
        for (int d = 0; d < 4; ++d)
#pragma unroll
            for (int r = 0; r < 16; ++r) X[(d * 16 + r) * 256] = o[d][r] * lam;
    }
    LDS_WAIT(); __syncthreads();
    if (map == 0) {
        float sub[4], ss[16];
#pragma unroll
        for (int d = 0; d < 4; ++d) sub[d] = subln[32 * d + r32] * one_m_lam_init;
#pragma unroll
        for (int r = 0; r < 16; ++r) { float s = 0.f;
#pragma unroll
            for (int d = 0; d < 4; ++d) { const float v = o[d][r] - X[(d * 16 + r) * 256]; o[d][r] = v; s += v * v; }
            ss[r] = s; }
#pragma unroll
        for (int off = 1; off < 32; off <<= 1)
#pragma unroll
            for (int r = 0; r < 16; ++r) ss[r] += __shfl_xor(ss[r], off);
#pragma unroll
        for (int r = 0; r < 16; ++r) { const float rn = rsqrtf(ss[r] * (1.0f / 128.0f) + 1e-6f); const size_t ro = (tok0 + att::crow(r, hi)) * 1024 + h * 128 + r32;
#pragma unroll
            for (int d = 0; d < 4; ++d) YC[ro + 32 * d] = (bf16)f2bf(o[d][r] * rn * sub[d] * bf2f(CG[ro + 32 * d])); }
    }
}
__device__ __forceinline__ void ln_row(const float* zrow, float* xf, bf16* xb, const float* g, const float* bta, int lane) {
    const GAS f32x4* zr = (const GAS f32x4*)zrow + lane;
    f32x4 v[16]; float s = 0.f;
#pragma unroll
    for (int j = 0; j < 16; ++j) { v[j] = zr[64 * j]; s += (v[j].x + v[j].y) + (v[j].z + v[j].w); }
    const float mean = wave_sum(s) * (1.f / DM); float s2 = 0.f;
#pragma unroll
    for (int j = 0; j < 16; ++j) { v[j] = v[j] - mean; s2 += (v[j].x * v[j].x + v[j].y * v[j].y) + (v[j].z * v[j].z + v[j].w * v[j].w); }
    const float rstd = 1.f / sqrtf(wave_sum(s2) * (1.f / DM) + LN_EPS);
    GAS f32x4* of = (GAS f32x4*)xf + lane; const GAS f32x4* gg = (const GAS f32x4*)g + lane; const GAS f32x4* bb = (const GAS f32x4*)bta + lane;
#pragma unroll
    for (int j = 0; j < 16; ++j) { const f32x4 y = v[j] * rstd * gg[64 * j] + bb[64 * j]; of[64 * j] = y;
        if (xb) ((GAS unsigned long long*)xb)[lane + 64 * j] = (unsigned long long)pk2(y.x, y.y) | ((unsigned long long)pk2(y.z, y.w) << 32); }
}
struct Args { const float* in[19]; float* out; unsigned char* ws; int ph_lo, ph_hi; };
constexpr int N_PHASES = 1 + 6 * DEPTH;
#ifndef PH_MASK
#define PH_MASK 0x7f
#endif
#ifndef P2_MASK
#define P2_MASK 15
#endif
#define IN(k) (lo <= (k) && (k) < hi)
#define SEAM(k) do { if (IN(k) && IN((k) + 1)) xcd_barrier(bar); } while (0)
template <int l> __device__ __forceinline__ void run_layer(const Args& args, LAS unsigned char* lds, const XcdBarrier& bar, const int lo, const int hi, const int G, const int bx, const int wave, const int lane) {
    unsigned char* ws = args.ws;
    const float* cosT = (const float*)(ws + WS_ROPE); const float* sinT = cosT + 4096 * 32;
    float* part = (float*)(ws + WS_PART);
    bf16* XBF = (bf16*)(ws + WS_XBF); float* X1 = (float*)(ws + WS_X1);
    bf16* AQKV = (bf16*)(ws + WS_AQKV); bf16* AG = (bf16*)(ws + WS_AG); bf16* CQB = (bf16*)(ws + WS_CQB); bf16* CKVB = (bf16*)(ws + WS_CKVB); bf16* BG = (bf16*)(ws + WS_BG);
    bf16* CQ = (bf16*)(ws + WS_CQ); bf16* CK = (bf16*)(ws + WS_CK); bf16* CV = (bf16*)(ws + WS_CV); bf16* CG = (bf16*)(ws + WS_CG); bf16* GATE = (bf16*)(ws + WS_GATE);
    bf16* QB = (bf16*)(ws + WS_QB); bf16* KB = (bf16*)(ws + WS_KB); bf16* VB = (bf16*)(ws + WS_VB); bf16* Y3 = (bf16*)(ws + WS_Y3);
    float* MF = (float*)(ws + WS_MF); bf16* MBF = (bf16*)(ws + WS_MBF);
    float* Z = args.out;

    (void)X1; (void)XBF;
        const int pb = 1 + 6 * l;
        if ((PH_MASK & 2) && IN(pb)) {
            pg8::Gemm g{XBF, (const bf16*)(ws + WS_WIN + l * SZ_WIN), M, NINP, DM}; pg8::StaticOrder S; S.init(M, NINP, G, bx);
            pg8::EpiH E{AQKV, AG, CQB, CKVB, BG, CQ, CK, CV, CG, GATE, KB, part, args.in[15] + (size_t)l * 12288, cosT, sinT};
            pg8::gemm_phase<pg8::EpiH, pg8::StaticOrder, true, true>(lds + RING_OFF, g, S, E);
        }
        SEAM(pb);
        if ((PH_MASK & 4) && IN(pb + 1)) {
            const float lam_init = (l == 0) ? 0.2f : 0.35550906759096926f;
            float lam;
            { const float a = wave_sum(args.in[7][l * 64 + lane] * args.in[8][l * 64 + lane]), b = wave_sum(args.in[9][l * 64 + lane] * args.in[10][l * 64 + lane]); lam = __expf(a) - __expf(b) + lam_init; }
            if (P2_MASK & 1) for (int u = bx; u < 1024; u += G) diff_unit(u, CQ, CK, CV, CG, Y3 + 2 * (size_t)M * 1024, args.in[11] + l * 128, lam, 1.0f - lam_init, lds);
            __syncthreads();
            if (P2_MASK & 2) for (int u = bx; u < 512; u += G) na_unit(u, AQKV, AQKV + (size_t)M * 1024, AQKV + 2 * (size_t)M * 1024, AG, Y3, args.in[6] + (size_t)l * 8 * 465, lds);
            __syncthreads();
            if (P2_MASK & 4) { pg8::Gemm g{CQB, (const bf16*)(ws + WS_WUQ + l * SZ_WUQ), M, 1536, 1536}; pg8::ListOrder S;
              if (G == 256) { S.nN = 6; S.first = bx; S.stride = 256; S.cnt = (bx < 128) ? 2 : 1; } else { S.nN = 6; S.first = bx; S.stride = G; S.cnt = (384 - bx + G - 1) / G; }
              pg8::EpiQ E{QB, part, cosT, sinT};
              pg8::gemm_phase<pg8::EpiQ, pg8::ListOrder, true, true>(lds + RING_OFF, g, S, E); }
            if (P2_MASK & 8) { pg8::Gemm g{CKVB, (const bf16*)(ws + WS_WUKV + l * SZ_WUKV), M, 2048, 512}; pg8::ListOrder S;
              if (G == 256) { S.nN = 8; if (bx < 128) { S.first = 384 + bx; S.stride = 1; S.cnt = 1; } else { S.first = bx - 128; S.stride = 128; S.cnt = 3; } } else { S.nN = 8; S.first = bx; S.stride = G; S.cnt = (512 - bx + G - 1) / G; }
              pg8::EpiKV E{KB, VB, part};
              pg8::gemm_phase<pg8::EpiKV, pg8::ListOrder, true, true>(lds + RING_OFF, g, S, E); }
        }
        SEAM(pb + 1);
        if ((PH_MASK & 8) && IN(pb + 2)) {
            for (int u = bx; u < 512; u += G) mla_unit(u, QB, KB, VB, BG, Y3 + (size_t)M * 1024, lds);
        }
        SEAM(pb + 2);
        if ((PH_MASK & 16) && IN(pb + 3)) {
            pg8::Gemm g{Y3, (const bf16*)(ws + WS_WO + l * SZ_WO), 3 * M, 3 * 4096, 1024}; pg8::MergeOrder S; S.b.init(M, DM, G, bx);
            pg8::EpiMerge E{GATE, MF, MBF};
            pg8::gemm_phase<pg8::EpiMerge, pg8::MergeOrder, true, true>(lds + RING_OFF, g, S, E);
        }
        SEAM(pb + 3);
        if ((PH_MASK & 32) && IN(pb + 4)) {
            pg8::Gemm g{MBF, (const bf16*)(ws + WS_WOUT + l * SZ_WOUT), M, DM, DM}; pg8::StaticOrder S; S.init(M, DM, G, bx);
            pg8::EpiZ E{(l == 0) ? args.in[0] : (const float*)X1, Z, DN_ALPHA};
            pg8::gemm_phase<pg8::EpiZ, pg8::StaticOrder, true, true>(lds + RING_OFF, g, S, E);
        }
        SEAM(pb + 4);
        if ((PH_MASK & 64) && IN(pb + 5)) {
            const int gw = bx * NWAVES + wave, NGW = G * NWAVES; const bool last = (l == DEPTH - 1);
            for (int m = gw; m < M; m += NGW) ln_row(Z + (size_t)m * DM, (last ? Z : X1) + (size_t)m * DM, last ? nullptr : XBF + (size_t)m * DM, args.in[17] + l * DM, args.in[18] + l * DM, lane);
        }
        SEAM(pb + 5);
}
__global__ void __launch_bounds__(NWAVES * 64, 2) mk_fwd(Args args) {
    extern __shared__ __attribute__((aligned(16))) unsigned char lds_raw[];
    LAS unsigned char* lds = (LAS unsigned char*)lds_raw;
    volatile LAS unsigned* MISC = (volatile LAS unsigned*)(lds + MISC_OFF);
    const int tid = threadIdx.x, lane = tid & 63, wave = __builtin_amdgcn_readfirstlane(tid >> 6);
    const int G = gridDim.x, bx = blockIdx.x;
    unsigned char* ws = args.ws;
    gu32* ctl = (gu32*)(ws + WS_CTL);
    for (int u = tid; u < (LDS_BYTES - LDSCTL_OFF) / 4; u += NWAVES * 64) ((LAS unsigned*)(lds + LDSCTL_OFF))[u] = 0u;
    __syncthreads();
    const int lo = args.ph_lo, hi = args.ph_hi;
    XcdBarrier bar; bar.bar = (unsigned*)(ctl + CW_BAR); bar.x = 0; bar.st = nullptr;
    if (hi - lo > 1) bar = xcd_barrier_post((unsigned*)(ctl + CW_BAR), MISC + 8);
    const float* cosT = (const float*)(ws + WS_ROPE); const float* sinT = cosT + 4096 * 32;
    float* part = (float*)(ws + WS_PART);
    bf16* XBF = (bf16*)(ws + WS_XBF); float* X1 = (float*)(ws + WS_X1);
    bf16* AQKV = (bf16*)(ws + WS_AQKV); bf16* AG = (bf16*)(ws + WS_AG); bf16* CQB = (bf16*)(ws + WS_CQB); bf16* CKVB = (bf16*)(ws + WS_CKVB); bf16* BG = (bf16*)(ws + WS_BG);
    bf16* CQ = (bf16*)(ws + WS_CQ); bf16* CK = (bf16*)(ws + WS_CK); bf16* CV = (bf16*)(ws + WS_CV); bf16* CG = (bf16*)(ws + WS_CG); bf16* GATE = (bf16*)(ws + WS_GATE);
    bf16* QB = (bf16*)(ws + WS_QB); bf16* KB = (bf16*)(ws + WS_KB); bf16* VB = (bf16*)(ws + WS_VB); bf16* Y3 = (bf16*)(ws + WS_Y3);
    float* MF = (float*)(ws + WS_MF); bf16* MBF = (bf16*)(ws + WS_MBF);
    float* Z = args.out;

    if ((PH_MASK & 1) && IN(0)) {
        LAS float* scr = (LAS float*)(lds + RING_OFF + wave * 16384);
        const int gw = bx * NWAVES + wave, NGW = G * NWAVES;
        constexpr int I_IN = (DM / 64) * (NIN / 32), I_UQ = (1536 / 64) * (1536 / 32), I_UKV = (512 / 64) * (2048 / 32), I_O = (1024 / 64) * (4096 / 32), I_OUT = (4096 / 64) * (4096 / 32);
        constexpr int I_LAYER = I_IN + I_UQ + I_UKV + 3 * I_O + I_OUT;
        for (int it = gw; it < DEPTH * I_LAYER; it += NGW) {
            const int l = it / I_LAYER; int r = it - l * I_LAYER;
            if (r < I_IN) { p0_transpose_item(args.in[1] + (size_t)l * DM * NIN, DM, NIN, (bf16*)(ws + WS_WIN + l * SZ_WIN), 1, nullptr, scr, r, lane); continue; } r -= I_IN;
            if (r < I_UQ) { p0_transpose_item(args.in[2] + (size_t)l * 1536 * 1536, 1536, 1536, (bf16*)(ws + WS_WUQ + l * SZ_WUQ), 2, args.in[3] + l * 1536, scr, r, lane); continue; } r -= I_UQ;
            if (r < I_UKV) { p0_transpose_item(args.in[4] + (size_t)l * 512 * 2048, 512, 2048, (bf16*)(ws + WS_WUKV + l * SZ_WUKV), 0, args.in[5] + l * 512, scr, r, lane); continue; } r -= I_UKV;
            if (r < 3 * I_O) { const int br = r / I_O; p0_transpose_item(args.in[12 + br] + (size_t)l * 1024 * 4096, 1024, 4096, (bf16*)(ws + WS_WO + l * SZ_WO) + (size_t)br * 4096 * 1024, 0, nullptr, scr, r - br * I_O, lane); continue; } r -= 3 * I_O;
            p0_transpose_item(args.in[16] + (size_t)l * 4096 * 4096, 4096, 4096, (bf16*)(ws + WS_WOUT + l * SZ_WOUT), 0, nullptr, scr, r, lane);
        }
        const size_t gt = (size_t)bx * (NWAVES * 64) + tid, NGT = (size_t)G * NWAVES * 64;
        for (int l = 0; l < DEPTH; ++l) {
            GAS v4u* z = (GAS v4u*)(ws + WS_WIN + l * SZ_WIN + (size_t)NIN * DM * 2);
            for (size_t i = gt; i < (size_t)(NINP - NIN) * DM * 2 / 16; i += NGT) z[i] = (v4u){0u, 0u, 0u, 0u};
        }
        { const GAS f32x4* xs = (const GAS f32x4*)args.in[0]; GAS v4u* xd = (GAS v4u*)XBF;
          for (size_t i = gt; i < (size_t)M * DM / 8; i += NGT) { const f32x4 a = xs[2 * i], b = xs[2 * i + 1]; xd[i] = (v4u){pk2(a.x, a.y), pk2(a.z, a.w), pk2(b.x, b.y), pk2(b.z, b.w)}; } }
        for (size_t i = gt; i < (size_t)4096 * 32; i += NGT) { float c, s; sincos_tab((int)(i >> 5), (int)(i & 31), c, s); ((float*)cosT)[i] = c; ((float*)sinT)[i] = s; }
    }
    SEAM(0);

    run_layer<0>(args, lds, bar, lo, hi, G, bx, wave, lane);
    run_layer<1>(args, lds, bar, lo, hi, G, bx, wave, lane);
#undef IN
#undef SEAM
}

extern "C" void kernel_launch(void* const* d_in, const int* in_sizes, int n_in, void* d_out, int out_size, void* d_ws, size_t ws_size, hipStream_t stream) {
    static int grid = 0;
    if (grid == 0) {
        if (n_in != 19 || in_sizes[0] != M * DM || out_size != M * DM || ws_size < WS_END) { fprintf(stderr, "kernel_launch: shape mismatch: n_in %d in0 %d out %d ws %zu (need %zu)\n", n_in, n_in > 0 ? in_sizes[0] : -1, out_size, ws_size, (size_t)WS_END); grid = -1; return; }
        int dev = 0, cus = 0, per_cu = 0;
        if (hipGetDevice(&dev) != hipSuccess || hipDeviceGetAttribute(&cus, hipDeviceAttributeMultiprocessorCount, dev) != hipSuccess) { fprintf(stderr, "kernel_launch: device query failed\n"); grid = -1; return; }
        if (hipFuncSetAttribute((const void*)mk_fwd, hipFuncAttributeMaxDynamicSharedMemorySize, LDS_BYTES) != hipSuccess) { fprintf(stderr, "kernel_launch: hipFuncSetAttribute failed\n"); grid = -1; return; }
        if (hipOccupancyMaxActiveBlocksPerMultiprocessor(&per_cu, (const void*)mk_fwd, NWAVES * 64, LDS_BYTES) != hipSuccess || per_cu < 1) fprintf(stderr, "kernel_launch: note: occupancy query reports %d workgroups per CU\n", per_cu);
        (void)hipGetLastError();
        grid = cus;
    }
    if (grid < 0) return;
    if (hipMemsetAsync((char*)d_ws + WS_CTL, 0, CTL_ZERO_BYTES, stream) != hipSuccess) { fprintf(stderr, "kernel_launch: memset failed\n"); return; }
    Args a{};
    for (int i = 0; i < 19; ++i) a.in[i] = (const float*)d_in[i];
    a.out = (float*)d_out; a.ws = (unsigned char*)d_ws;
#if MK_ONE_LAUNCH
    a.ph_lo = 0; a.ph_hi = N_PHASES;
    hipLaunchKernelGGL(mk_fwd, dim3(grid), dim3(NWAVES * 64), LDS_BYTES, stream, a);
#else
    for (int p = 0; p < N_PHASES; ++p) { a.ph_lo = p; a.ph_hi = p + 1; hipLaunchKernelGGL(mk_fwd, dim3(grid), dim3(NWAVES * 64), LDS_BYTES, stream, a); }
#endif
    const hipError_t le = hipPeekAtLastError();
    if (le != hipSuccess) fprintf(stderr, "kernel_launch: launch failed: %s\n", hipGetErrorName(le));
}
```

Baseline: 10.52 ms.

## Quantize merge gates to uint8, drop fp32 merge buffer, prefetch attention LDS reads

```diff
diff --git a/kernel.hip b/kernel.hip
--- a/kernel.hip
+++ b/kernel.hip
@@ -1,6 +1,13 @@
 #include <hip/hip_runtime.h>
 #include <cstdio>
 #include <cstdint>
+#ifndef PROBE_ZERO_B
+#define PROBE_ZERO_B 0
+#endif
+#ifndef REP_MASK
+#define REP_MASK 0
+#endif
+#define NREP(bit) (((REP_MASK) >> (bit)) & 1 ? 2 : 1)
 #ifndef MK_ONE_LAUNCH
 #define MK_ONE_LAUNCH 1
 #endif
@@ -82,28 +89,31 @@
     bf16_t *AQKV, *AG, *CQB, *CKVB, *BG, *CQ, *CK, *CV, *CG, *GATE, *KB; float* part; const float* bmerge; const float* cosT; const float* sinT;
     __device__ __forceinline__ void operator()(const f32x4 (&acc)[2][2][4][2], const Unit& u, int wr, int wc, int fr, int fq) const {
         const int pn = u.pn; const int row0 = u.pm * BM + wr * 64 + fr;
-        if (pn >= 28 && pn < 36) {
-            bf16_t* dst = (pn < 32) ? CQ : CK; const int colt = ((pn - 28) & 3) * 256; const int i0 = 4 * (4 * (wc & 1) + fq);
+        if ((pn >= 28 && pn < 36) || pn == 92) {
+            const int i0 = 4 * (4 * (wc & 1) + fq); f32x4 cs[2][4], sn[2][4];
 #pragma unroll
             for (int ai = 0; ai < 2; ++ai)
 #pragma unroll
-                for (int m = 0; m < 4; ++m) { const int row = row0 + ai * HALF + m * 16; const int pos = row & 4095;
-                    const f32x4 cs = *(const f32x4*)(cosT + pos * 32 + i0), sn = *(const f32x4*)(sinT + pos * 32 + i0);
-#pragma unroll
-                    for (int bj = 0; bj < 2; ++bj) { const f32x4 x1 = acc[ai][bj][m][0], x2 = acc[ai][bj][m][1]; const f32x4 o1 = x1 * cs - x2 * sn, o2 = x2 * cs + x1 * sn;
-                        bf16_t* p = dst + (size_t)row * 1024 + colt + 64 * (2 * bj + (wc >> 1)) + i0; *(u32x2*)p = pack4(o1); *(u32x2*)(p + 32) = pack4(o2); } }
-            return; }
-        if (pn == 92) {
-            if (wc < 2) { const int i0 = 4 * (4 * (wc & 1) + fq);
+                for (int m = 0; m < 4; ++m) { const int pos = (row0 + ai * HALF + m * 16) & 4095; cs[ai][m] = *(const f32x4*)(cosT + pos * 32 + i0); sn[ai][m] = *(const f32x4*)(sinT + pos * 32 + i0); }
+            if (pn != 92) {
+                bf16_t* dst = (pn < 32) ? CQ : CK; const int colt = ((pn - 28) & 3) * 256;
 #pragma unroll
                 for (int ai = 0; ai < 2; ++ai)
 #pragma unroll
-                    for (int m = 0; m < 4; ++m) { const int row = row0 + ai * HALF + m * 16; const int pos = row & 4095;
-                        const f32x4 cs = *(const f32x4*)(cosT + pos * 32 + i0), sn = *(const f32x4*)(sinT + pos * 32 + i0);
-                        const f32x4 x1 = acc[ai][0][m][0], x2 = acc[ai][0][m][1]; const u32x2 w1 = pack4(x1 * cs - x2 * sn), w2 = pack4(x2 * cs + x1 * sn);
+                    for (int m = 0; m < 4; ++m) { const int row = row0 + ai * HALF + m * 16;
+#pragma unroll
+                        for (int bj = 0; bj < 2; ++bj) { const f32x4 x1 = acc[ai][bj][m][0], x2 = acc[ai][bj][m][1]; const f32x4 o1 = x1 * cs[ai][m] - x2 * sn[ai][m], o2 = x2 * cs[ai][m] + x1 * sn[ai][m];
+                            bf16_t* p = dst + (size_t)row * 1024 + colt + 64 * (2 * bj + (wc >> 1)) + i0; *(u32x2*)p = pack4(o1); *(u32x2*)(p + 32) = pack4(o2); } }
+            } else if (wc < 2) {
+#pragma unroll
+                for (int ai = 0; ai < 2; ++ai)
+#pragma unroll
+                    for (int m = 0; m < 4; ++m) { const int row = row0 + ai * HALF + m * 16;
+                        const f32x4 x1 = acc[ai][0][m][0], x2 = acc[ai][0][m][1]; const u32x2 w1 = pack4(x1 * cs[ai][m] - x2 * sn[ai][m]), w2 = pack4(x2 * cs[ai][m] + x1 * sn[ai][m]);
                         bf16_t* p = KB + (size_t)row * 1536 + 128 + i0;
 #pragma unroll
-                        for (int h = 0; h < 8; ++h) { *(u32x2*)(p + h * 192) = w1; *(u32x2*)(p + h * 192 + 32) = w2; } } }
+                        for (int h = 0; h < 8; ++h) { *(u32x2*)(p + h * 192) = w1; *(u32x2*)(p + h * 192 + 32) = w2; } }
+            }
             return; }
         bf16_t* dst; int ldc, colt, mode;
         if (pn < 12)      { mode = 0; dst = AQKV + (size_t)(pn >> 2) * TOK * 1024; ldc = 1024; colt = (pn & 3) * 256; }
@@ -129,7 +139,10 @@
                     if (mode == 1) { v0 = silu4(v0); v1 = silu4(v1); }
                     if (mode == 3) { v0 = sigm4(v0 + bv[bj][0]); v1 = sigm4(v1 + bv[bj][1]); }
                     if (mode == 4) { const f32x4 q0 = v0 * v0, q1 = v1 * v1; ss += ((q0[0] + q0[1]) + (q0[2] + q0[3])) + ((q1[0] + q1[1]) + (q1[2] + q1[3])); }
-                    *(u32x4*)(rowp + bj * HALF) = pack8(v0, v1); }
+                    if (mode == 3) { const f32x4 a = v0 * 255.f + 0.5f, b = v1 * 255.f + 0.5f;
+                        u32x2 w; w.x = (unsigned)a[0] | ((unsigned)a[1] << 8) | ((unsigned)a[2] << 16) | ((unsigned)a[3] << 24); w.y = (unsigned)b[0] | ((unsigned)b[1] << 8) | ((unsigned)b[2] << 16) | ((unsigned)b[3] << 24);
+                        *(u32x2*)((unsigned char*)GATE + (size_t)row * 12288 + col0 + bj * HALF) = w; }
+                    else *(u32x4*)(rowp + bj * HALF) = pack8(v0, v1); }
                 if (mode == 4) { ss += __shfl_xor(ss, 16); ss += __shfl_xor(ss, 32); if (fq == 0) part[(size_t)row * 32 + (pn - 16) * 4 + wc] = ss; } }
     }
 };
@@ -138,20 +151,33 @@
     bf16_t* QB; const float* part; const float* cosT; const float* sinT;
     __device__ __forceinline__ void operator()(const f32x4 (&acc)[2][2][4][2], const Unit& u, int wr, int wc, int fr, int fq) const {
         const int pn = u.pn; const int row0 = u.pm * BM + wr * 64 + fr; const int i0 = 4 * (4 * (wc & 1) + fq);
-#pragma unroll
-        for (int ai = 0; ai < 2; ++ai)
-#pragma unroll
-            for (int m = 0; m < 4; ++m) { const int row = row0 + ai * HALF + m * 16; const f32x4* pp = (const f32x4*)(part + (size_t)row * 32); float s = 0.f;
-#pragma unroll
-                for (int t = 0; t < 6; ++t) { const f32x4 q = pp[t]; s += (q[0] + q[1]) + (q[2] + q[3]); }
-                const float rs = rsqrtf(s * (1.0f / 1536.0f) + 1e-6f);
-                if (pn < 4) {
-#pragma unroll
-                    for (int bj = 0; bj < 2; ++bj) *(u32x4*)(QB + (size_t)row * 1536 + (2 * pn + bj) * 192 + wc * 32 + 8 * fq) = pack8(acc[ai][bj][m][0] * rs, acc[ai][bj][m][1] * rs);
-                } else { const int pos = row & 4095; const f32x4 cs = *(const f32x4*)(cosT + pos * 32 + i0), sn = *(const f32x4*)(sinT + pos * 32 + i0);
-#pragma unroll
-                    for (int bj = 0; bj < 2; ++bj) { const f32x4 x1 = acc[ai][bj][m][0] * rs, x2 = acc[ai][bj][m][1] * rs; const int head = 4 * (pn - 4) + 2 * bj + (wc >> 1);
-                        bf16_t* p = QB + (size_t)row * 1536 + head * 192 + 128 + i0; *(u32x2*)p = pack4(x1 * cs - x2 * sn); *(u32x2*)(p + 32) = pack4(x2 * cs + x1 * sn); } } }
+        const float wsel = (fq < 2) ? 1.f : 0.f;
+#pragma unroll
+        for (int ai = 0; ai < 2; ++ai) {
+            float rs[4];
+            { f32x4 pa[4], pb[4];
+#pragma unroll
+              for (int m = 0; m < 4; ++m) { const f32x4* pp = (const f32x4*)(part + (size_t)(row0 + ai * HALF + m * 16) * 32); pa[m] = pp[fq]; pb[m] = pp[4 + (fq & 1)]; }
+#pragma unroll
+              for (int m = 0; m < 4; ++m) { const f32x4 a = pa[m], b = pb[m];
+                  float s = ((a[0] + a[1]) + (a[2] + a[3])) + wsel * ((b[0] + b[1]) + (b[2] + b[3])); s += __shfl_xor(s, 16); s += __shfl_xor(s, 32);
+                  rs[m] = rsqrtf(s * (1.0f / 1536.0f) + 1e-6f); } }
+            if (pn < 4) {
+#pragma unroll
+                for (int m = 0; m < 4; ++m) { const int row = row0 + ai * HALF + m * 16;
+#pragma unroll
+                    for (int bj = 0; bj < 2; ++bj) *(u32x4*)(QB + (size_t)row * 1536 + (2 * pn + bj) * 192 + wc * 32 + 8 * fq) = pack8(acc[ai][bj][m][0] * rs[m], acc[ai][bj][m][1] * rs[m]); }
+            } else {
+                f32x4 cs[4], sn[4];
+#pragma unroll
+                for (int m = 0; m < 4; ++m) { const int pos = (row0 + ai * HALF + m * 16) & 4095; cs[m] = *(const f32x4*)(cosT + pos * 32 + i0); sn[m] = *(const f32x4*)(sinT + pos * 32 + i0); }
+#pragma unroll
+                for (int m = 0; m < 4; ++m) { const int row = row0 + ai * HALF + m * 16;
+#pragma unroll
+                    for (int bj = 0; bj < 2; ++bj) { const f32x4 x1 = acc[ai][bj][m][0] * rs[m], x2 = acc[ai][bj][m][1] * rs[m]; const int head = 4 * (pn - 4) + 2 * bj + (wc >> 1);
+                        bf16_t* p = QB + (size_t)row * 1536 + head * 192 + 128 + i0; *(u32x2*)p = pack4(x1 * cs[m] - x2 * sn[m]); *(u32x2*)(p + 32) = pack4(x2 * cs[m] + x1 * sn[m]); } }
+            }
+        }
     }
 };
 struct EpiKV {
@@ -159,11 +185,17 @@
     bf16_t* KB; bf16_t* VB; const float* part;
     __device__ __forceinline__ void operator()(const f32x4 (&acc)[2][2][4][2], const Unit& u, int wr, int wc, int fr, int fq) const {
         const int pn = u.pn; const int row0 = u.pm * BM + wr * 64 + fr;
+        f32x4 pa[2][4];
 #pragma unroll
         for (int ai = 0; ai < 2; ++ai)
 #pragma unroll
-            for (int m = 0; m < 4; ++m) { const int row = row0 + ai * HALF + m * 16; const f32x4* pp = (const f32x4*)(part + (size_t)row * 32 + 24); const f32x4 a = pp[0], b = pp[1];
-                const float rs = rsqrtf((((a[0] + a[1]) + (a[2] + a[3])) + ((b[0] + b[1]) + (b[2] + b[3]))) * (1.0f / 512.0f) + 1e-6f);
+            for (int m = 0; m < 4; ++m) pa[ai][m] = ((const f32x4*)(part + (size_t)(row0 + ai * HALF + m * 16) * 32 + 24))[fq & 1];
+#pragma unroll
+        for (int ai = 0; ai < 2; ++ai)
+#pragma unroll
+            for (int m = 0; m < 4; ++m) { const int row = row0 + ai * HALF + m * 16; const f32x4 a = pa[ai][m];
+                float s = (a[0] + a[1]) + (a[2] + a[3]); s += __shfl_xor(s, 16);
+                const float rs = rsqrtf(s * (1.0f / 512.0f) + 1e-6f);
                 *(u32x4*)(KB + (size_t)row * 1536 + pn * 192 + wc * 32 + 8 * fq) = pack8(acc[ai][0][m][0] * rs, acc[ai][0][m][1] * rs);
                 *(u32x4*)(VB + (size_t)row * 1024 + pn * 128 + wc * 32 + 8 * fq) = pack8(acc[ai][1][m][0] * rs, acc[ai][1][m][1] * rs); }
     }
@@ -171,17 +203,29 @@
 struct EpiMerge {
     static constexpr bool PERM = true, AFTER_DRAIN = false;
     const bf16_t* GATE; float* MF; bf16_t* MBF;
+    static __device__ __forceinline__ f32x4 u8x4(unsigned w) { f32x4 o; o[0] = (float)(w & 0xffu); o[1] = (float)((w >> 8) & 0xffu); o[2] = (float)((w >> 16) & 0xffu); o[3] = (float)(w >> 24); return o * (1.0f / 255.0f); }
+    template <int SEG> __device__ __forceinline__ void run(const f32x4 (&acc)[2][2][4][2], int row0, int col0) const {
+#pragma unroll
+        for (int ai = 0; ai < 2; ++ai)
+#pragma unroll
+          for (int mh = 0; mh < 2; ++mh) { u32x2 g[2][2]; u32x4 p[2][2];
+#pragma unroll
+            for (int mm = 0; mm < 2; ++mm)
+#pragma unroll
+                for (int bj = 0; bj < 2; ++bj) { const size_t row = (size_t)(row0 + ai * HALF + (2 * mh + mm) * 16); const int c = col0 + bj * HALF;
+                    g[mm][bj] = *(const u32x2*)((const unsigned char*)GATE + row * 12288 + SEG * 4096 + c);
+                    if (SEG > 0) p[mm][bj] = *(const u32x4*)(MBF + row * 4096 + c); }
+#pragma unroll
+            for (int mm = 0; mm < 2; ++mm)
+#pragma unroll
+                for (int bj = 0; bj < 2; ++bj) { const int m = 2 * mh + mm; const size_t row = (size_t)(row0 + ai * HALF + m * 16); const int c = col0 + bj * HALF;
+                    f32x4 v0 = acc[ai][bj][m][0] * u8x4(g[mm][bj].x), v1 = acc[ai][bj][m][1] * u8x4(g[mm][bj].y);
+                    if (SEG > 0) { v0 += bf_lo4(p[mm][bj]); v1 += bf_hi4(p[mm][bj]); }
+                    *(u32x4*)(MBF + row * 4096 + c) = pack8(v0, v1); } }
+    }
     __device__ __forceinline__ void operator()(const f32x4 (&acc)[2][2][4][2], const Unit& u, int wr, int wc, int fr, int fq) const {
         const int seg = u.pm >> 6, pm = u.pm & 63, pn = u.pn & 15; const int row0 = pm * BM + wr * 64 + fr, col0 = pn * BM + wc * 32 + 8 * fq;
-#pragma unroll
-        for (int ai = 0; ai < 2; ++ai)
-#pragma unroll
-            for (int m = 0; m < 4; ++m) { const int row = row0 + ai * HALF + m * 16;
-#pragma unroll
-                for (int bj = 0; bj < 2; ++bj) { const int c = col0 + bj * HALF; const u32x4 g = *(const u32x4*)(GATE + (size_t)row * 12288 + seg * 4096 + c);
-                    f32x4 v0 = acc[ai][bj][m][0] * bf_lo4(g), v1 = acc[ai][bj][m][1] * bf_hi4(g); float* mp = MF + (size_t)row * 4096 + c;
-                    if (seg > 0) { v0 += *(const f32x4*)mp; v1 += *(const f32x4*)(mp + 4); }
-                    if (seg < 2) { *(f32x4*)mp = v0; *(f32x4*)(mp + 4) = v1; } else *(u32x4*)(MBF + (size_t)row * 4096 + c) = pack8(v0, v1); } }
+        if (seg == 0) run<0>(acc, row0, col0); else if (seg == 1) run<1>(acc, row0, col0); else run<2>(acc, row0, col0);
     }
 };
 struct EpiZ {
@@ -190,12 +234,16 @@
     __device__ __forceinline__ void operator()(const f32x4 (&acc)[2][2][4][2], const Unit& u, int wr, int wc, int fr, int fq) const {
         const int row0 = u.pm * BM + wr * 64 + fr, col0 = u.pn * BM + wc * 32 + 8 * fq;
 #pragma unroll
-        for (int ai = 0; ai < 2; ++ai)
-#pragma unroll
-            for (int m = 0; m < 4; ++m) { const size_t ro = (size_t)(row0 + ai * HALF + m * 16) * 4096 + col0;
-#pragma unroll
-                for (int bj = 0; bj < 2; ++bj) { const float* xp = X + ro + bj * HALF; float* zp = Z + ro + bj * HALF;
-                    *(f32x4*)zp = *(const f32x4*)xp * alpha + acc[ai][bj][m][0]; *(f32x4*)(zp + 4) = *(const f32x4*)(xp + 4) * alpha + acc[ai][bj][m][1]; } }
+        for (int ai = 0; ai < 2; ++ai) { f32x4 x0[4][2], x1[4][2];
+#pragma unroll
+            for (int m = 0; m < 4; ++m)
+#pragma unroll
+                for (int bj = 0; bj < 2; ++bj) { const float* xp = X + (size_t)(row0 + ai * HALF + m * 16) * 4096 + col0 + bj * HALF; x0[m][bj] = *(const f32x4*)xp; x1[m][bj] = *(const f32x4*)(xp + 4); }
+#pragma unroll
+            for (int m = 0; m < 4; ++m)
+#pragma unroll
+                for (int bj = 0; bj < 2; ++bj) { float* zp = Z + (size_t)(row0 + ai * HALF + m * 16) * 4096 + col0 + bj * HALF;
+                    *(f32x4*)zp = x0[m][bj] * alpha + acc[ai][bj][m][0]; *(f32x4*)(zp + 4) = x1[m][bj] * alpha + acc[ai][bj][m][1]; } }
     }
 };
 struct MergeOrder {
@@ -396,6 +444,27 @@
     p0 = __builtin_amdgcn_mfma_f32_32x32x16_bf16(b0, q, p0, 0, 0, 0);
     p1 = __builtin_amdgcn_mfma_f32_32x32x16_bf16(b1, q, p1, 0, 0, 0); }
 }
+template <int KW, int ND0, int NDL, int GS> __device__ __forceinline__ void qkt_pf(f32x16& p0, f32x16& p1, const ALAS char* Ks, const bf16x8 (&qr)[ND0 > 0 ? ND0 : 1], const ALAS char* QL_, int r32, int hi, int kcb0) {
+  constexpr int ND = ND0 + NDL, NG = (ND + GS - 1) / GS;
+  p0 = f32x16{}; p1 = f32x16{}; const ALAS char* QL = QL_;
+  if (NDL > 0) asm volatile("" : "+v"(QL));
+  const int swz = (r32 & 7) << 4; const ALAS char* k0 = Ks + r32 * (KW * 2); const ALAS char* k1 = Ks + (32 + r32) * (KW * 2);
+  bf16x8 b0[2][GS], b1[2][GS], ql[2][GS];
+#define QKT_RD(g, buf) do { _Pragma("unroll") for (int _t = 0; _t < GS; ++_t) { const int _d = (g) * GS + _t; if (_d < ND) { const int _cb = (kcb0 + _d * 32 + hi * 16) ^ swz; \
+      b0[buf][_t] = *(const ALAS bf16x8*)(k0 + _cb); b1[buf][_t] = *(const ALAS bf16x8*)(k1 + _cb); if (_d >= ND0) ql[buf][_t] = *(const ALAS bf16x8*)(QL + (_d - ND0) * 1024); } } } while (0)
+  QKT_RD(0, 0);
+#pragma unroll
+  for (int g = 0; g < NG; ++g) {
+    ASBAR();
+    if (g + 1 < NG) QKT_RD(g + 1, (g + 1) & 1);
+    ASBAR();
+#pragma unroll
+    for (int t = 0; t < GS; ++t) { const int d = g * GS + t; if (d < ND) { const bf16x8 q = (d < ND0) ? qr[d < ND0 ? d : 0] : ql[g & 1][t];
+        p0 = __builtin_amdgcn_mfma_f32_32x32x16_bf16(b0[g & 1][t], q, p0, 0, 0, 0);
+        p1 = __builtin_amdgcn_mfma_f32_32x32x16_bf16(b1[g & 1][t], q, p1, 0, 0, 0); } }
+  }
+#undef QKT_RD
+}
 __device__ __forceinline__ int v_st(int k, int c) { const int kk = (k & ~0xC) | ((k & 4) << 1) | ((k & 8) >> 1); return ((kk >> 3) * 4 + (c >> 5)) * 512 + ((kk & 7) * 32 + (c & 31)) * 2; }
 __device__ __forceinline__ int v_rd_base(int lane) { return ((lane & 3) << 3) | (((lane >> 2) & 3) << 6) | (((lane >> 4) & 1) << 5) | (((lane >> 5) & 1) << 8); }
 constexpr int v_rd_off(int d0, int ks, int half) { return d0 * 512 + ks * 4096 + half * 2048; }
@@ -413,6 +482,28 @@
 }
 __device__ __forceinline__ void pv_d0(f32x16 (&o)[4], int vb, bf16x8 pa0, bf16x8 pa1, bf16x8 pa2, bf16x8 pa3) {
   pv_one<0>(o[0], vb, pa0, pa1, pa2, pa3); pv_one<1>(o[1], vb, pa0, pa1, pa2, pa3); pv_one<2>(o[2], vb, pa0, pa1, pa2, pa3); pv_one<3>(o[3], vb, pa0, pa1, pa2, pa3);
+}
+template <int D0> __device__ __forceinline__ void pv_rd8(int vb, s16x4 (&x)[8]) {
+  x[0] = tr_read<v_rd_off(D0, 0, 0)>(vb); x[1] = tr_read<v_rd_off(D0, 0, 1)>(vb); x[2] = tr_read<v_rd_off(D0, 1, 0)>(vb); x[3] = tr_read<v_rd_off(D0, 1, 1)>(vb);
+  x[4] = tr_read<v_rd_off(D0, 2, 0)>(vb); x[5] = tr_read<v_rd_off(D0, 2, 1)>(vb); x[6] = tr_read<v_rd_off(D0, 3, 0)>(vb); x[7] = tr_read<v_rd_off(D0, 3, 1)>(vb);
+}
+__device__ __forceinline__ void pv_mma4(f32x16& od, const s16x4 (&x)[8], bf16x8 pa0, bf16x8 pa1, bf16x8 pa2, bf16x8 pa3) {
+#define APK(L, H) (bf16x8){L[0], L[1], L[2], L[3], H[0], H[1], H[2], H[3]}
+  od = __builtin_amdgcn_mfma_f32_32x32x16_bf16(pa0, APK(x[0], x[1]), od, 0, 0, 0);
+  od = __builtin_amdgcn_mfma_f32_32x32x16_bf16(pa1, APK(x[2], x[3]), od, 0, 0, 0);
+  od = __builtin_amdgcn_mfma_f32_32x32x16_bf16(pa2, APK(x[4], x[5]), od, 0, 0, 0);
+  od = __builtin_amdgcn_mfma_f32_32x32x16_bf16(pa3, APK(x[6], x[7]), od, 0, 0, 0);
+#undef APK
+}
+__device__ __forceinline__ void pv_d0_pf(f32x16 (&o)[4], int vb, bf16x8 pa0, bf16x8 pa1, bf16x8 pa2, bf16x8 pa3) {
+  s16x4 A[8], B[8];
+  pv_rd8<0>(vb, A); pv_rd8<1>(vb, B);
+  asm volatile("s_waitcnt lgkmcnt(8)" ::: "memory"); ASBAR(); pv_mma4(o[0], A, pa0, pa1, pa2, pa3); ASBAR();
+  pv_rd8<2>(vb, A);
+  asm volatile("s_waitcnt lgkmcnt(8)" ::: "memory"); ASBAR(); pv_mma4(o[1], B, pa0, pa1, pa2, pa3); ASBAR();
+  pv_rd8<3>(vb, B);
+  asm volatile("s_waitcnt lgkmcnt(8)" ::: "memory"); ASBAR(); pv_mma4(o[2], A, pa0, pa1, pa2, pa3); ASBAR();
+  asm volatile("s_waitcnt lgkmcnt(0)" ::: "memory"); ASBAR(); pv_mma4(o[3], B, pa0, pa1, pa2, pa3);
 }
 struct NoHook { __device__ __forceinline__ void operator()(f32x16&, f32x16&, int) const {} };
 template <int KW, int NDL> struct Geo { static constexpr int SHM_V = 16384, SHM_K = 64 * KW * 2, OFF_K = 2 * SHM_V, OFF_WS = OFF_K + 2 * SHM_K, OFF_Q = OFF_WS + 8 * 256, BYTES = OFF_Q + 8 * NDL * 1024; };
@@ -479,7 +570,7 @@
 #undef A_SWAIT
 #undef A_RESC
 }
-template <int KW, int ND0, int NDL, class P, class Hook>
+template <int KW, int ND0, int NDL, int PF, class P, class Hook>
 __device__ __forceinline__ void attn_core_simple(const bf16_t* __restrict__ Qw, const bf16_t* __restrict__ Kh, const bf16_t* __restrict__ Vh, const int ldk, const int ldv,
                                                  const int kcb0, const int NT, ALAS char* lds, const Hook& hook, f32x16 (&o)[4]) {
   typedef Geo<KW, NDL> G; constexpr int KROWB = KW * 2, KCH = KW / 8, KPT = (64 * KCH) / 512;
@@ -510,7 +601,8 @@
   for (int j = 0; j < NT; ++j) {
     const int b = j & 1;
     if (j + 1 < NT) A_SLOAD((j + 1) * 64);
-    ASBAR(); qkt<KW, ND0, NDL>(p0, p1, K_lds + b * G::SHM_K, qr, QL, r32, hi, kcb0); hook(p0, p1, j);
+    ASBAR(); if constexpr (PF > 0) qkt_pf<KW, ND0, NDL, PF>(p0, p1, K_lds + b * G::SHM_K, qr, QL, r32, hi, kcb0); else qkt<KW, ND0, NDL>(p0, p1, K_lds + b * G::SHM_K, qr, QL, r32, hi, kcb0);
+    hook(p0, p1, j);
     partialSM<P>(p0, p1, m_reg, mn, al);
     if (__any(al < 1.f)) { if (hi == 0) al_l[r32] = al; asm volatile("s_waitcnt lgkmcnt(0)" ::: "memory");
 #pragma unroll
@@ -518,7 +610,7 @@
 #pragma unroll
         for (int d = 0; d < 4; ++d) o[d][r] *= sa; } }
     finishSM(p0, p1, al, l_reg, pa0, pa1, pa2, pa3); ASBAR();
-    pv_d0(o, vb0 + b * G::SHM_V, pa0, pa1, pa2, pa3);
+    if constexpr (PF > 0) pv_d0_pf(o, vb0 + b * G::SHM_V, pa0, pa1, pa2, pa3); else pv_d0(o, vb0 + b * G::SHM_V, pa0, pa1, pa2, pa3);
     if (j + 1 < NT) { asm volatile("s_waitcnt vmcnt(0)" ::: "memory"); A_SWRITE(b ^ 1); }
     __syncthreads();
   }
@@ -727,7 +819,7 @@
     NaHook hook{tab, qc, r0 + (wid >> 1), kr0, hi, cmask};
     const size_t kbase = ((size_t)b * SEQ + kr0 * 64) * 1024 + h * 128;
     f32x16 o[4];
-    att::attn_core_simple<128, 0, 8, att::PolNA, NaHook>(AQ + (tok0 + r32) * 1024 + h * 128 + hi * 8, AK + kbase, AV + kbase, 1024, 1024, 0, 12, (LAS char*)lds, hook, o);
+    att::attn_core_simple<128, 0, 8, 0, att::PolNA, NaHook>(AQ + (tok0 + r32) * 1024 + h * 128 + hi * 8, AK + kbase, AV + kbase, 1024, 1024, 0, 12, (LAS char*)lds, hook, o);
     store_gated(o, AG, YA, tok0, h * 128, r32, hi);
 }
 __device__ __forceinline__ void mla_unit(int u, const bf16* QB, const bf16* KB, const bf16* VB, const bf16* BG, bf16* YB, LAS unsigned char* lds) {
@@ -735,7 +827,7 @@
     int tid_ = threadIdx.x; asm volatile("" : "+v"(tid_)); const int tid = tid_, wid = tid >> 6, lane = tid & 63, r32 = lane & 31, hi = lane >> 5;
     const size_t tok0 = (size_t)b * SEQ + qb * 256 + wid * 32;
     f32x16 o[4]; att::NoHook nh;
-    att::attn_core_simple<192, 8, 4, att::PolMLA, att::NoHook>(QB + (tok0 + r32) * 1536 + h * 192 + hi * 8, KB + (size_t)b * SEQ * 1536 + h * 192, VB + (size_t)b * SEQ * 1024 + h * 128, 1536, 1024, 0, 64, (LAS char*)lds, nh, o);
+    att::attn_core_simple<192, 8, 4, 0, att::PolMLA, att::NoHook>(QB + (tok0 + r32) * 1536 + h * 192 + hi * 8, KB + (size_t)b * SEQ * 1536 + h * 192, VB + (size_t)b * SEQ * 1024 + h * 128, 1536, 1024, 0, 64, (LAS char*)lds, nh, o);
     store_gated(o, BG, YB, tok0, h * 128, r32, hi);
 }
 __device__ __forceinline__ void diff_unit(int u, const bf16* CQ, const bf16* CK, const bf16* CV, const bf16* CG, bf16* YC, const float* subln, float lam, float one_m_lam_init, LAS unsigned char* lds) {
@@ -743,7 +835,7 @@
     int tid_ = threadIdx.x; asm volatile("" : "+v"(tid_)); const int tid = tid_, wid = tid >> 6, lane = tid & 63, r32 = lane & 31, hi = lane >> 5, map = wid >> 2, w4 = wid & 3;
     const size_t tok0 = (size_t)b * SEQ + qb * 128 + w4 * 32; const size_t kvb = (size_t)b * SEQ * 1024 + h * 128;
     f32x16 o[4]; att::NoHook nh;
-    att::attn_core<128, 4, 0, att::PolDiff, att::NoHook>(CQ + (tok0 + r32) * 1024 + h * 128 + map * 64 + hi * 8, CK + kvb, CV + kvb, 1024, 1024, map * 128, 64, (LAS char*)lds, nh, o);
+    att::attn_core_simple<128, 4, 0, 4, att::PolDiff, att::NoHook>(CQ + (tok0 + r32) * 1024 + h * 128 + map * 64 + hi * 8, CK + kvb, CV + kvb, 1024, 1024, map * 128, 64, (LAS char*)lds, nh, o);
     LAS float* X = (LAS float*)(lds + DIFF_X_OFF) + w4 * 64 + lane;
     if (map == 1) {
 #pragma unroll
@@ -808,13 +900,15 @@
 
     (void)X1; (void)XBF;
         const int pb = 1 + 6 * l;
-        if ((PH_MASK & 2) && IN(pb)) {
+        if ((PH_MASK & 2) && IN(pb)) for (int rep = 0; rep < NREP(1); ++rep) {
+            if (rep) __syncthreads();
             pg8::Gemm g{XBF, (const bf16*)(ws + WS_WIN + l * SZ_WIN), M, NINP, DM}; pg8::StaticOrder S; S.init(M, NINP, G, bx);
             pg8::EpiH E{AQKV, AG, CQB, CKVB, BG, CQ, CK, CV, CG, GATE, KB, part, args.in[15] + (size_t)l * 12288, cosT, sinT};
             pg8::gemm_phase<pg8::EpiH, pg8::StaticOrder, true, true>(lds + RING_OFF, g, S, E);
         }
         SEAM(pb);
-        if ((PH_MASK & 4) && IN(pb + 1)) {
+        if ((PH_MASK & 4) && IN(pb + 1)) for (int rep = 0; rep < NREP(2); ++rep) {
+            if (rep) __syncthreads();
             const float lam_init = (l == 0) ? 0.2f : 0.35550906759096926f;
             float lam;
             { const float a = wave_sum(args.in[7][l * 64 + lane] * args.in[8][l * 64 + lane]), b = wave_sum(args.in[9][l * 64 + lane] * args.in[10][l * 64 + lane]); lam = __expf(a) - __expf(b) + lam_init; }
@@ -832,17 +926,24 @@
               pg8::gemm_phase<pg8::EpiKV, pg8::ListOrder, true, true>(lds + RING_OFF, g, S, E); }
         }
         SEAM(pb + 1);
-        if ((PH_MASK & 8) && IN(pb + 2)) {
+        if ((PH_MASK & 8) && IN(pb + 2)) for (int rep = 0; rep < NREP(3); ++rep) {
+            if (rep) __syncthreads();
+#if PROBE_ZERO_B
+            { GAS v4u* z = (GAS v4u*)(Y3 + (size_t)M * 1024); const size_t gt = (size_t)bx * 512 + threadIdx.x; for (size_t i = gt; i < (size_t)M * 1024 * 2 / 16; i += (size_t)G * 512) z[i] = (v4u){0u, 0u, 0u, 0u}; }
+#else
             for (int u = bx; u < 512; u += G) mla_unit(u, QB, KB, VB, BG, Y3 + (size_t)M * 1024, lds);
+#endif
         }
         SEAM(pb + 2);
-        if ((PH_MASK & 16) && IN(pb + 3)) {
+        if ((PH_MASK & 16) && IN(pb + 3)) for (int rep = 0; rep < NREP(4); ++rep) {
+            if (rep) __syncthreads();
             pg8::Gemm g{Y3, (const bf16*)(ws + WS_WO + l * SZ_WO), 3 * M, 3 * 4096, 1024}; pg8::MergeOrder S; S.b.init(M, DM, G, bx);
             pg8::EpiMerge E{GATE, MF, MBF};
             pg8::gemm_phase<pg8::EpiMerge, pg8::MergeOrder, true, true>(lds + RING_OFF, g, S, E);
         }
         SEAM(pb + 3);
-        if ((PH_MASK & 32) && IN(pb + 4)) {
+        if ((PH_MASK & 32) && IN(pb + 4)) for (int rep = 0; rep < NREP(5); ++rep) {
+            if (rep) __syncthreads();
             pg8::Gemm g{MBF, (const bf16*)(ws + WS_WOUT + l * SZ_WOUT), M, DM, DM}; pg8::StaticOrder S; S.init(M, DM, G, bx);
             pg8::EpiZ E{(l == 0) ? args.in[0] : (const float*)X1, Z, DN_ALPHA};
             pg8::gemm_phase<pg8::EpiZ, pg8::StaticOrder, true, true>(lds + RING_OFF, g, S, E);
@@ -876,7 +977,8 @@
     float* MF = (float*)(ws + WS_MF); bf16* MBF = (bf16*)(ws + WS_MBF);
     float* Z = args.out;
 
-    if ((PH_MASK & 1) && IN(0)) {
+    if ((PH_MASK & 1) && IN(0)) for (int rep = 0; rep < NREP(0); ++rep) {
+        if (rep) __syncthreads();
         LAS float* scr = (LAS float*)(lds + RING_OFF + wave * 16384);
         const int gw = bx * NWAVES + wave, NGW = G * NWAVES;
         constexpr int I_IN = (DM / 64) * (NIN / 32), I_UQ = (1536 / 64) * (1536 / 32), I_UKV = (512 / 64) * (2048 / 32), I_O = (1024 / 64) * (4096 / 32), I_OUT = (4096 / 64) * (4096 / 32);
```

Result: faster. 10.27 ms (-2.4%).
